# Performance work log

Hardware: AMD Instinct MI355X
Metric: run time of the kernel (lower is better)

The kernel has to match this reference:

```python
"""One inference step of a 4-layer hybrid autoregressive decoder trunk, run for a prompt group and a
sample group that share the same weights.

Each layer: the four mixing branches run in parallel on the same input h. They are gated linear
attention (GLA), sliding-window GQA with ALiBi and attention sinks, RWKV-7 time mixing, and
cross-attention into 256 memory tokens. The branches come from one combined input projection.
Each branch is projected to D_MODEL, the branches are merged by per-channel sigmoid gates, and one
output projection follows. Then the DeepNorm post-LayerNorm residual, a SwiGLU FFN, and a second
DeepNorm post-LayerNorm.

Inputs
  x_prompt   (BATCH, SEQ, D_MODEL)          prompt tokens at positions 0..SEQ-1
  x_sample   (DEC_BATCH, DEC_SEQ, D_MODEL)  new tokens at positions PAST_LEN..PAST_LEN+DEC_SEQ-1
  mem_prompt (BATCH, MEM_TOKENS, D_MODEL)   memory tokens of the prompt requests
  cache_swa_k, cache_swa_v (DEPTH, DEC_BATCH, WINDOW, SWA_KV_HEADS, SWA_HEAD_DIM)
      the last min(WINDOW, PAST_LEN) window k/v rows
  cache_mem_k, cache_mem_v (DEPTH, DEC_BATCH, MEM_TOKENS, MEM_HEADS, MEM_HEAD_DIM)
      memory keys / values
  state_gla        (DEPTH, DEC_BATCH, GLA_HEADS, GLA_DK, GLA_DV)         GLA matrix state
  state_rwkv       (DEPTH, DEC_BATCH, RWKV_HEADS, RWKV_HEAD, RWKV_HEAD)  RWKV-7 state [value, key]
  state_rwkv_shift (DEPTH, DEC_BATCH, 1, RWKV_COLS)  previous token's RWKV projected features
  followed by the per-layer weights, stacked on a leading DEPTH axis.

Output tuple
  y_prompt (BATCH, SEQ, D_MODEL), y_sample (DEC_BATCH, DEC_SEQ, D_MODEL),
  new_swa_k_prompt, new_swa_v_prompt (DEPTH, BATCH, WINDOW, SWA_KV_HEADS, SWA_HEAD_DIM),
  new_mem_k_prompt, new_mem_v_prompt (DEPTH, BATCH, MEM_TOKENS, MEM_HEADS, MEM_HEAD_DIM),
  new_gla_prompt        (DEPTH, BATCH, GLA_HEADS, GLA_DK, GLA_DV),
  new_rwkv_prompt       (DEPTH, BATCH, RWKV_HEADS, RWKV_HEAD, RWKV_HEAD),
  new_rwkv_shift_prompt (DEPTH, BATCH, 1, RWKV_COLS),
  new_swa_k_sample, new_swa_v_sample (DEPTH, DEC_BATCH, WINDOW, SWA_KV_HEADS, SWA_HEAD_DIM),
  new_gla_sample        (DEPTH, DEC_BATCH, GLA_HEADS, GLA_DK, GLA_DV),
  new_rwkv_sample       (DEPTH, DEC_BATCH, RWKV_HEADS, RWKV_HEAD, RWKV_HEAD),
  new_rwkv_shift_sample (DEPTH, DEC_BATCH, 1, RWKV_COLS)
"""
import math
import jax
import jax.numpy as jnp
from jax import lax

D_MODEL = 2048
BATCH = 2
SEQ = 4096
DEPTH = 4
DEC_BATCH = 32
DEC_SEQ = 4
PAST_LEN = 16384

N_BRANCH = 4
BRANCH_WIDTH = D_MODEL // 2
GLA_HEADS = 4
GLA_QK = BRANCH_WIDTH // 2
GLA_V = BRANCH_WIDTH
GLA_DK = GLA_QK // GLA_HEADS
GLA_DV = GLA_V // GLA_HEADS
GLA_GATE_RANK = 16
GLA_TAU = 16.0
GLA_CHUNK = 64
SWA_HEAD_DIM = 64
SWA_Q_HEADS = BRANCH_WIDTH // SWA_HEAD_DIM
SWA_KV_HEADS = 2
WINDOW = 128
SWA_BLOCK = 128
RWKV_HEAD = 64
RWKV_HEADS = BRANCH_WIDTH // RWKV_HEAD
RWKV_DECAY_RANK = 64
RWKV_A_RANK = 64
RWKV_GATE_RANK = 128
RWKV_SIZES = (BRANCH_WIDTH, BRANCH_WIDTH, BRANCH_WIDTH, RWKV_DECAY_RANK, RWKV_A_RANK, RWKV_GATE_RANK)
RWKV_COLS = 3 * BRANCH_WIDTH + RWKV_DECAY_RANK + RWKV_A_RANK + RWKV_GATE_RANK
MEM_TOKENS = 256
MEM_HEADS = 4
MEM_HEAD_DIM = BRANCH_WIDTH // MEM_HEADS
D_FF = -(-8 * D_MODEL // (3 * 256)) * 256
DEEPNORM_ALPHA = (2 * DEPTH) ** 0.25
DEEPNORM_BETA = (8 * DEPTH) ** -0.25
NEG = -1e30
IN_SIZES = (GLA_QK, GLA_QK, GLA_V, GLA_V, GLA_GATE_RANK,
            SWA_Q_HEADS * SWA_HEAD_DIM, SWA_KV_HEADS * SWA_HEAD_DIM, SWA_KV_HEADS * SWA_HEAD_DIM,
            RWKV_COLS, MEM_HEADS * MEM_HEAD_DIM, N_BRANCH * D_MODEL)


def _split(u, sizes):
    pts, acc = [], 0
    for s in sizes[:-1]:
        acc += s
        pts.append(acc)
    return jnp.split(u, pts, axis=-1)


def _heads(t, h):
    return t.reshape(t.shape[:-1] + (h, t.shape[-1] // h))


def layer_norm(x, g, b, eps=1e-5):
    xf = x.astype(jnp.float32)
    mu = xf.mean(-1, keepdims=True)
    var = jnp.mean(jnp.square(xf - mu), -1, keepdims=True)
    return ((xf - mu) * lax.rsqrt(var + eps) * g + b).astype(x.dtype)


def head_norm(o, g, b, eps):
    of = o.astype(jnp.float32)
    mu = of.mean(-1, keepdims=True)
    var = jnp.mean(jnp.square(of - mu), -1, keepdims=True)
    n = (of - mu) * lax.rsqrt(var + eps)
    return n.reshape(o.shape[:-2] + (-1,)) * g + b


def alibi_slopes():
    return 2.0 ** (-8.0 * jnp.arange(1, SWA_Q_HEADS + 1, dtype=jnp.float32) / SWA_Q_HEADS)


def sink_softmax(s, sink):
    m = jnp.maximum(s.max(-1, keepdims=True), sink)
    p = jnp.exp(s - m)
    return p / (p.sum(-1, keepdims=True) + jnp.exp(sink - m))


def gla_chunked(q, k, v, log_a, s0):
    B, L, H, _ = q.shape
    C = math.gcd(GLA_CHUNK, L)
    n = L // C

    def to_chunks(t):
        return t.reshape(B, n, C, H, t.shape[-1]).transpose(1, 0, 3, 2, 4)

    causal = jnp.tril(jnp.ones((C, C), dtype=bool))

    def step(S, inp):
        qi, ki, vi, ai = inp
        b = jnp.cumsum(ai, axis=-2)
        q_dec = qi * jnp.exp(b)
        att = jnp.einsum('bhtk,bhsk->bhts', q_dec, ki * jnp.exp(-b))
        att = jnp.where(causal, att, 0.0)
        o = jnp.einsum('bhts,bhsv->bhtv', att, vi) + jnp.einsum('bhtk,bhkv->bhtv', q_dec, S)
        b_last = b[:, :, -1:, :]
        S = (jnp.exp(b_last[:, :, 0, :])[..., None] * S
             + jnp.einsum('bhsk,bhsv->bhkv', ki * jnp.exp(b_last - b), vi))
        return S, o

    S, o = lax.scan(step, s0, (to_chunks(q), to_chunks(k), to_chunks(v), to_chunks(log_a)))
    return o.transpose(1, 0, 3, 2, 4).reshape(B, L, H, v.shape[-1]), S


def swa_banded(q, k, v, sinks):
    B, L, HQ, D = q.shape
    KV = k.shape[2]
    G = HQ // KV
    T = SWA_BLOCK
    nb = L // T
    qb = q.reshape(B, nb, T, KV, G, D)

    def with_prev(t):
        tb = t.reshape(B, nb, T, KV, D)
        prev = jnp.concatenate([jnp.zeros_like(tb[:, :1]), tb[:, :-1]], axis=1)
        return jnp.concatenate([prev, tb], axis=2)

    k2, v2 = with_prev(k), with_prev(v)
    s = jnp.einsum('bntkgd,bnskd->bnkgts', qb, k2).astype(jnp.float32) * SWA_HEAD_DIM ** -0.5
    dist = T + jnp.arange(T)[:, None] - jnp.arange(2 * T)[None, :]
    valid = (dist >= 0) & (dist <= WINDOW)
    valid = valid[None] & ((jnp.arange(nb) > 0)[:, None, None] | (jnp.arange(2 * T) >= T)[None, None, :])
    slopes = alibi_slopes().reshape(KV, G, 1, 1)
    s = jnp.where(valid[None, :, None, None], s - slopes * dist, NEG)
    p = sink_softmax(s, sinks.astype(jnp.float32).reshape(KV, G, 1, 1))
    o = jnp.einsum('bnkgts,bnskd->bntkgd', p.astype(v.dtype), v2)
    return o.reshape(B, L, HQ, D)


def swa_with_buffer(q, k, v, kbuf, vbuf, sinks):
    B, L, HQ, D = q.shape
    KV = k.shape[2]
    G = HQ // KV
    W = kbuf.shape[1]
    kc = jnp.concatenate([kbuf.astype(k.dtype), k], axis=1)
    vc = jnp.concatenate([vbuf.astype(v.dtype), v], axis=1)
    s = jnp.einsum('btkgd,bskd->bkgts', q.reshape(B, L, KV, G, D), kc).astype(jnp.float32) * SWA_HEAD_DIM ** -0.5
    dist = W + jnp.arange(L)[:, None] - jnp.arange(W + L)[None, :]
    valid = (dist >= 0) & (dist <= WINDOW)
    slopes = alibi_slopes().reshape(KV, G, 1, 1)
    s = jnp.where(valid, s - slopes * dist, NEG)
    p = sink_softmax(s, sinks.astype(jnp.float32).reshape(KV, G, 1, 1))
    o = jnp.einsum('bkgts,bskd->btkgd', p.astype(v.dtype), vc).reshape(B, L, HQ, D)
    return o, kc[:, L:], vc[:, L:]


def rwkv7_scan(r, w, k, v, kk, a, s0):
    def step(S, inp):
        rt, wt, kt, vt, kkt, at = inp
        S = (S * wt[:, :, None, :]
             - jnp.einsum('bhvk,bhk->bhv', S, kkt)[..., None] * (kkt * at)[:, :, None, :]
             + vt[..., None] * kt[:, :, None, :])
        return S, jnp.einsum('bhvk,bhk->bhv', S, rt)

    xs = tuple(t.transpose(1, 0, 2, 3) for t in (r, w, k, v, kk, a))
    S, y = lax.scan(step, s0, xs)
    return y.transpose(1, 0, 2, 3), S


def rwkv7_branch(ru, prev, s0, p):
    B, L, _ = ru.shape
    f32 = jnp.float32
    shifted = jnp.concatenate([prev.astype(ru.dtype), ru[:, :-1]], axis=1)
    xm = (ru + (shifted - ru) * p['rwkv_mu']).astype(f32)
    r, k, v, wd, ad, gd = _split(xm, RWKV_SIZES)
    log_w = -jax.nn.softplus(-(p['rwkv_w0'] + jnp.tanh(wd) @ p['rwkv_w2'])) - 0.5
    decay = jnp.exp(-jnp.exp(log_w))
    a = jax.nn.sigmoid(p['rwkv_a0'] + ad @ p['rwkv_a2'])
    g = jax.nn.sigmoid(gd) @ p['rwkv_g2']
    kk = _heads(k * p['rwkv_k_k'], RWKV_HEADS)
    kk = kk / jnp.maximum(jnp.sqrt(jnp.sum(kk * kk, axis=-1, keepdims=True)), 1e-12)
    k = k * (1.0 + (a - 1.0) * p['rwkv_k_a'])
    rh, kh, vh, ah, wh = (_heads(t, RWKV_HEADS) for t in (r, k, v, a, decay))
    y, S = rwkv7_scan(rh, wh, kh, vh, kk, ah, s0.astype(f32))
    y = head_norm(y, p['rwkv_ln_g'], p['rwkv_ln_b'], 64e-5)
    bonus = (jnp.sum(rh * kh * p['rwkv_r_k'], axis=-1, keepdims=True) * vh).reshape(B, L, BRANCH_WIDTH)
    out = (y + bonus) * g
    return out.astype(ru.dtype), S.astype(s0.dtype), ru[:, -1:]


def mem_attend(q, mk, mv):
    s = jnp.einsum('bthd,bmhd->bhtm', q, mk.astype(q.dtype)).astype(jnp.float32) * MEM_HEAD_DIM ** -0.5
    pr = jax.nn.softmax(s, axis=-1)
    return jnp.einsum('bhtm,bmhd->bthd', pr.astype(q.dtype), mv.astype(q.dtype))


def trunk_layer(h, p, mem_k, mem_v, gla_s0, rwkv_s0, rwkv_prev, swa_kbuf, swa_vbuf):
    B, L, _ = h.shape
    f32 = jnp.float32
    u = h @ p['w_in']
    gq, gk, gv, gr, ga, sq, sk, sv, ru, mq, gpre = _split(u, IN_SIZES)

    log_a = jax.nn.log_sigmoid((ga @ p['gla_a_up'] + p['gla_a_b']).astype(f32)) / GLA_TAU
    o_a, gla_s = gla_chunked(_heads(gq, GLA_HEADS).astype(f32) * GLA_DK ** -0.5,
                             _heads(gk, GLA_HEADS).astype(f32),
                             _heads(gv, GLA_HEADS).astype(f32),
                             _heads(log_a, GLA_HEADS), gla_s0.astype(f32))
    o_a = (head_norm(o_a, p['gla_norm_g'], p['gla_norm_b'], 1e-5) * jax.nn.silu(gr.astype(f32))).astype(h.dtype)

    q_b = _heads(sq, SWA_Q_HEADS)
    k_b = _heads(sk, SWA_KV_HEADS)
    v_b = _heads(sv, SWA_KV_HEADS)
    if swa_kbuf is None:
        o_b = swa_banded(q_b, k_b, v_b, p['swa_sinks'])
        new_kbuf, new_vbuf = k_b[:, L - WINDOW:], v_b[:, L - WINDOW:]
    else:
        o_b, new_kbuf, new_vbuf = swa_with_buffer(q_b, k_b, v_b, swa_kbuf, swa_vbuf, p['swa_sinks'])
    o_b = o_b.reshape(B, L, BRANCH_WIDTH).astype(h.dtype)

    o_c, rwkv_s, rwkv_last = rwkv7_branch(ru, rwkv_prev, rwkv_s0, p)

    o_m = mem_attend(_heads(mq, MEM_HEADS), mem_k, mem_v).reshape(B, L, BRANCH_WIDTH).astype(h.dtype)

    branches = jnp.stack([o_a, o_b, o_c.astype(h.dtype), o_m], axis=2)
    gate = jax.nn.sigmoid(gpre.reshape(B, L, N_BRANCH, D_MODEL) + p['gate_b'])
    merged = jnp.einsum('btnd,btnd->btd', gate, jnp.einsum('btnw,nwd->btnd', branches, p['w_branch']))
    x = layer_norm(DEEPNORM_ALPHA * h + merged @ p['w_out'], p['ln1_g'], p['ln1_b'])

    gg, uu = jnp.split(x @ p['w_gu'], 2, axis=-1)
    x = layer_norm(DEEPNORM_ALPHA * x + (jax.nn.silu(gg) * uu) @ p['w_down'], p['ln2_g'], p['ln2_b'])
    return x, new_kbuf, new_vbuf, gla_s, rwkv_s, rwkv_last


def setup_inputs(seed: int = 0) -> dict:
    key = jax.random.key(seed)
    ks = iter(jax.random.split(key, 64))
    f32 = jnp.float32

    def nrm(shape, scale=1.0):
        return jax.random.normal(next(ks), shape, f32) * scale

    def near(shape, center, noise=0.05):
        return center + nrm(shape, noise)

    beta = DEEPNORM_BETA
    win_rows = min(WINDOW, PAST_LEN)
    n_in = sum(IN_SIZES)
    return {
        'x_prompt': nrm((BATCH, SEQ, D_MODEL)),
        'x_sample': nrm((DEC_BATCH, DEC_SEQ, D_MODEL)),
        'mem_prompt': nrm((BATCH, MEM_TOKENS, D_MODEL)),
        'cache_swa_k': nrm((DEPTH, DEC_BATCH, win_rows, SWA_KV_HEADS, SWA_HEAD_DIM)),
        'cache_swa_v': nrm((DEPTH, DEC_BATCH, win_rows, SWA_KV_HEADS, SWA_HEAD_DIM)),
        'cache_mem_k': nrm((DEPTH, DEC_BATCH, MEM_TOKENS, MEM_HEADS, MEM_HEAD_DIM)),
        'cache_mem_v': nrm((DEPTH, DEC_BATCH, MEM_TOKENS, MEM_HEADS, MEM_HEAD_DIM)),
        'state_gla': nrm((DEPTH, DEC_BATCH, GLA_HEADS, GLA_DK, GLA_DV)),
        'state_rwkv': nrm((DEPTH, DEC_BATCH, RWKV_HEADS, RWKV_HEAD, RWKV_HEAD), 0.3),
        'state_rwkv_shift': nrm((DEPTH, DEC_BATCH, 1, RWKV_COLS)),
        'w_in': nrm((DEPTH, D_MODEL, n_in), D_MODEL ** -0.5),
        'gate_b': nrm((DEPTH, N_BRANCH, D_MODEL), 0.1),
        'gla_a_up': nrm((DEPTH, GLA_GATE_RANK, GLA_QK), GLA_GATE_RANK ** -0.5),
        'gla_a_b': nrm((DEPTH, GLA_QK), 0.1),
        'gla_norm_g': near((DEPTH, GLA_V), 1.0),
        'gla_norm_b': nrm((DEPTH, GLA_V), 0.02),
        'swa_sinks': nrm((DEPTH, SWA_Q_HEADS), 0.5),
        'rwkv_mu': jax.random.uniform(next(ks), (DEPTH, RWKV_COLS), f32),
        'rwkv_w0': nrm((DEPTH, BRANCH_WIDTH), 0.5),
        'rwkv_w2': nrm((DEPTH, RWKV_DECAY_RANK, BRANCH_WIDTH), RWKV_DECAY_RANK ** -0.5),
        'rwkv_a0': nrm((DEPTH, BRANCH_WIDTH), 0.1),
        'rwkv_a2': nrm((DEPTH, RWKV_A_RANK, BRANCH_WIDTH), RWKV_A_RANK ** -0.5),
        'rwkv_g2': nrm((DEPTH, RWKV_GATE_RANK, BRANCH_WIDTH), RWKV_GATE_RANK ** -0.5),
        'rwkv_k_k': near((DEPTH, BRANCH_WIDTH), 0.85),
        'rwkv_k_a': near((DEPTH, BRANCH_WIDTH), 1.0),
        'rwkv_r_k': nrm((DEPTH, RWKV_HEADS, RWKV_HEAD), 0.1),
        'rwkv_ln_g': near((DEPTH, BRANCH_WIDTH), 1.0),
        'rwkv_ln_b': nrm((DEPTH, BRANCH_WIDTH), 0.02),
        'w_mem_kv': nrm((DEPTH, D_MODEL, 2 * MEM_HEADS * MEM_HEAD_DIM), D_MODEL ** -0.5),
        'w_branch': nrm((DEPTH, N_BRANCH, BRANCH_WIDTH, D_MODEL), BRANCH_WIDTH ** -0.5 * beta),
        'w_out': nrm((DEPTH, D_MODEL, D_MODEL), D_MODEL ** -0.5 * beta),
        'ln1_g': near((DEPTH, D_MODEL), 1.0),
        'ln1_b': nrm((DEPTH, D_MODEL), 0.02),
        'w_gu': nrm((DEPTH, D_MODEL, 2 * D_FF), D_MODEL ** -0.5),
        'w_down': nrm((DEPTH, D_FF, D_MODEL), D_FF ** -0.5 * beta),
        'ln2_g': near((DEPTH, D_MODEL), 1.0),
        'ln2_b': nrm((DEPTH, D_MODEL), 0.02),
    }


def reference(x_prompt, x_sample, mem_prompt, cache_swa_k, cache_swa_v, cache_mem_k, cache_mem_v,
              state_gla, state_rwkv, state_rwkv_shift, w_in, gate_b, gla_a_up, gla_a_b, gla_norm_g,
              gla_norm_b, swa_sinks, rwkv_mu, rwkv_w0, rwkv_w2, rwkv_a0, rwkv_a2, rwkv_g2, rwkv_k_k,
              rwkv_k_a, rwkv_r_k, rwkv_ln_g, rwkv_ln_b, w_mem_kv, w_branch, w_out, ln1_g, ln1_b,
              w_gu, w_down, ln2_g, ln2_b):
    stacked = {'w_in': w_in, 'gate_b': gate_b, 'gla_a_up': gla_a_up, 'gla_a_b': gla_a_b,
               'gla_norm_g': gla_norm_g, 'gla_norm_b': gla_norm_b, 'swa_sinks': swa_sinks,
               'rwkv_mu': rwkv_mu, 'rwkv_w0': rwkv_w0, 'rwkv_w2': rwkv_w2, 'rwkv_a0': rwkv_a0,
               'rwkv_a2': rwkv_a2, 'rwkv_g2': rwkv_g2, 'rwkv_k_k': rwkv_k_k, 'rwkv_k_a': rwkv_k_a,
               'rwkv_r_k': rwkv_r_k, 'rwkv_ln_g': rwkv_ln_g, 'rwkv_ln_b': rwkv_ln_b,
               'w_mem_kv': w_mem_kv, 'w_branch': w_branch, 'w_out': w_out, 'ln1_g': ln1_g,
               'ln1_b': ln1_b, 'w_gu': w_gu, 'w_down': w_down, 'ln2_g': ln2_g, 'ln2_b': ln2_b}
    bp = x_prompt.shape[0]
    yp, ys = x_prompt, x_sample
    p_swk, p_swv, p_mk, p_mv, p_gla, p_rw, p_rs = [], [], [], [], [], [], []
    s_swk, s_swv, s_gla, s_rw, s_rs = [], [], [], [], []
    for l in range(DEPTH):
        p = {name: arr[l] for name, arr in stacked.items()}
        mk, mv = jnp.split(mem_prompt @ p['w_mem_kv'], 2, axis=-1)
        mk, mv = _heads(mk, MEM_HEADS), _heads(mv, MEM_HEADS)
        gla0 = jnp.zeros((bp, GLA_HEADS, GLA_DK, GLA_DV), jnp.float32)
        rwkv0 = jnp.zeros((bp, RWKV_HEADS, RWKV_HEAD, RWKV_HEAD), jnp.float32)
        prev0 = jnp.zeros((bp, 1, RWKV_COLS), x_prompt.dtype)
        yp, kb, vb, gs, rs, rl = trunk_layer(yp, p, mk, mv, gla0, rwkv0, prev0, None, None)
        p_swk.append(kb); p_swv.append(vb); p_mk.append(mk); p_mv.append(mv)
        p_gla.append(gs); p_rw.append(rs); p_rs.append(rl)
        ys, kb, vb, gs, rs, rl = trunk_layer(ys, p, cache_mem_k[l], cache_mem_v[l], state_gla[l],
                                            state_rwkv[l], state_rwkv_shift[l],
                                            cache_swa_k[l], cache_swa_v[l])
        s_swk.append(kb); s_swv.append(vb); s_gla.append(gs); s_rw.append(rs); s_rs.append(rl)
    return (yp, ys,
            jnp.stack(p_swk), jnp.stack(p_swv), jnp.stack(p_mk), jnp.stack(p_mv),
            jnp.stack(p_gla), jnp.stack(p_rw), jnp.stack(p_rs),
            jnp.stack(s_swk), jnp.stack(s_swv), jnp.stack(s_gla), jnp.stack(s_rw), jnp.stack(s_rs))
```

## Files before the change

### kernel.hip

```cpp
#include <hip/hip_runtime.h>
#include <cstdio>
#include <cstdint>
#include <cstring>

#define LAS __attribute__((address_space(3)))
typedef unsigned short bf16_t;
typedef short bf16x8 __attribute__((ext_vector_type(8)));
typedef float f32x4 __attribute__((ext_vector_type(4)));
typedef float f32x2 __attribute__((ext_vector_type(2)));
typedef unsigned u32x4 __attribute__((ext_vector_type(4)));
typedef unsigned u32x2 __attribute__((ext_vector_type(2)));

constexpr int DM = 2048, NL = 4;
constexpr int PB = 2, PS = 4096, MP = PB * PS;
constexpr int SB = 32, SS = 4, MS = SB * SS;
constexpr int MT = MP + MS;
constexpr int MPAD = 8448;
constexpr int NIN = 16912, NINP = 17152;
constexpr int U_GQ = 0, U_GK = 512, U_GV = 1024, U_GR = 2048, U_GA = 3072, U_SQ = 3328, U_SK = 4352, U_SV = 4480, U_RU = 4608, U_MQ = 7936, U_GP = 8960;
constexpr int RWC = 3328, BW = 1024, DFF = 5632, MEMT = 256;
constexpr float ALPHA = 1.681792830507429f;

constexpr size_t O_YP = 0;
constexpr size_t O_YS = O_YP + (size_t)MP * DM;
constexpr size_t O_SWKP = O_YS + (size_t)MS * DM;
constexpr size_t O_SWVP = O_SWKP + (size_t)NL * PB * 128 * 128;
constexpr size_t O_MKP = O_SWVP + (size_t)NL * PB * 128 * 128;
constexpr size_t O_MVP = O_MKP + (size_t)NL * PB * 256 * 1024;
constexpr size_t O_GLAP = O_MVP + (size_t)NL * PB * 256 * 1024;
constexpr size_t O_RWP = O_GLAP + (size_t)NL * PB * 4 * 128 * 256;
constexpr size_t O_RSP = O_RWP + (size_t)NL * PB * 16 * 64 * 64;
constexpr size_t O_SWKS = O_RSP + (size_t)NL * PB * RWC;
constexpr size_t O_SWVS = O_SWKS + (size_t)NL * SB * 128 * 128;
constexpr size_t O_GLAS = O_SWVS + (size_t)NL * SB * 128 * 128;
constexpr size_t O_RWS = O_GLAS + (size_t)NL * SB * 4 * 128 * 256;
constexpr size_t O_RSS = O_RWS + (size_t)NL * SB * 16 * 64 * 64;
constexpr size_t O_END = O_RSS + (size_t)NL * SB * RWC;
static_assert(O_END == 52881408, "output size");

constexpr size_t al256(size_t x) { return (x + 255) & ~(size_t)255; }
constexpr size_t WS_CTL = 0;
constexpr size_t WS_WIN = 65536;
constexpr size_t WS_WMEM = WS_WIN + (size_t)NL * NINP * DM * 2;
constexpr size_t WS_WBR = WS_WMEM + (size_t)NL * DM * DM * 2;
constexpr size_t WS_WOUT = WS_WBR + (size_t)NL * 4 * DM * BW * 2;
constexpr size_t WS_WGU = WS_WOUT + (size_t)NL * DM * DM * 2;
constexpr size_t WS_WDN = WS_WGU + (size_t)NL * 2 * DFF * DM * 2;
constexpr size_t WS_HF = WS_WDN + (size_t)NL * DM * DFF * 2;
constexpr size_t WS_HB = WS_HF + (size_t)MPAD * DM * 4;
constexpr size_t WS_U = WS_HB + (size_t)MPAD * DM * 2;
constexpr size_t WS_BR = WS_U + (size_t)MPAD * NINP * 2;
constexpr size_t WS_MG = WS_BR + (size_t)4 * MPAD * BW * 2;
constexpr size_t WS_MGB = WS_MG + (size_t)MPAD * DM * 4;
constexpr size_t WS_Y = WS_MGB + (size_t)MPAD * DM * 2;
constexpr size_t WS_X1F = WS_Y + (size_t)MPAD * DM * 4;
constexpr size_t WS_X1B = WS_X1F + (size_t)MPAD * DM * 4;
constexpr size_t WS_ACT = WS_X1B + (size_t)MPAD * DM * 2;
constexpr size_t WS_MEMB = WS_ACT + (size_t)MPAD * DFF * 2;
constexpr size_t WS_MKB = WS_MEMB + (size_t)512 * DM * 2;
constexpr size_t WS_MVT = WS_MKB + (size_t)NL * 512 * 1024 * 2;
constexpr size_t WS_SC = WS_MVT + (size_t)NL * 8 * 256 * 256 * 2;
constexpr size_t WS_PB = WS_SC + (size_t)8 * 4096 * 256 * 4;
constexpr size_t WS_RW = WS_PB + (size_t)8 * 4096 * 256 * 2;
constexpr size_t RW_ARR = (size_t)MPAD * BW * 4;
constexpr int GL_NCH = 512 + 128;
constexpr size_t WS_GLQD = WS_RW + 8 * RW_ARR;
constexpr size_t WS_GLKH = WS_GLQD + (size_t)GL_NCH * 8192 * 2;
constexpr size_t WS_GLE = WS_GLKH + (size_t)GL_NCH * 8192 * 2;
constexpr size_t WS_GLVT = WS_GLE + (size_t)GL_NCH * 4096 * 2;
constexpr size_t WS_GLGC = WS_GLVT + (size_t)GL_NCH * 16384 * 2;
constexpr int RB_NCH = PB * 16 * 256 + SB * 16;
constexpr int RB_EL = 9216;
constexpr int RB_QP = 4608, RB_KHP = 5760, RB_VT = 7296, RB_EP = 8832;
constexpr size_t WS_RB = WS_GLGC + (size_t)GL_NCH * 128 * 4;
constexpr size_t WS_RAW = WS_RB + (size_t)RB_NCH * RB_EL * 2;
constexpr size_t WS_LRW = WS_RAW + (size_t)2 * MPAD * BW * 2;
constexpr size_t WS_END = WS_LRW + (size_t)NL * 16 * 64 * 256 * 2;

__device__ __forceinline__ float bf2f(bf16_t b) { return __uint_as_float(((unsigned)b) << 16); }
typedef __bf16 bf16v2_t __attribute__((ext_vector_type(2)));
__device__ __forceinline__ unsigned pk2(float lo, float hi) { const f32x2 v = {lo, hi}; return __builtin_bit_cast(unsigned, __builtin_convertvector(v, bf16v2_t)); }
__device__ __forceinline__ bf16_t f2bf(float f) { return (bf16_t)(pk2(f, 0.f) & 0xffffu); }
__device__ __forceinline__ float wave_sum(float v) {
#pragma unroll
    for (int o = 32; o > 0; o >>= 1) v += __shfl_xor(v, o, 64);
    return v;
}
__device__ __forceinline__ float wave_max(float v) {
#pragma unroll
    for (int o = 32; o > 0; o >>= 1) v = fmaxf(v, __shfl_xor(v, o, 64));
    return v;
}
__device__ __forceinline__ float sigmoidf_(float x) { return 1.0f / (1.0f + __expf(-x)); }
__device__ __forceinline__ float softplusf_(float x) { return fmaxf(x, 0.f) + log1pf(__expf(-fabsf(x))); }
__device__ __forceinline__ float softplus_fast(float x) { return fmaxf(x, 0.f) + __logf(1.0f + __expf(-fabsf(x))); }
__device__ __forceinline__ float tanh_fast(float x) { return 1.0f - 2.0f / (1.0f + __expf(2.0f * x)); }

namespace pg8 {
constexpr int BM = 256, BK = 64, HALF = 128, HTB = HALF * BK * 2, STAGE_BYTES = 8 * HTB, NXCD = 8, WGM = 8;
__host__ __device__ __forceinline__ int lds_byte(int r, int c) { const int st = (r >> 4) * 2 + (c >> 5), rr = r & 15, cc = c & 31, ob = rr * 64 + cc * 2; return st * 1024 + (ob ^ (((ob >> 9) & 1) << 5)); }
__host__ __device__ __forceinline__ void stage_rc(int b, int& R, int& C) { const int st = b / 1024, sb = b % 1024, swz = sb ^ (((sb >> 9) & 1) << 5); R = (st >> 1) * 16 + swz / 64; C = (st & 1) * 32 + (swz % 64) / 2; }
__host__ __device__ __forceinline__ int perm32(int rho) { const int n = rho >> 4, i = rho & 15; return 8 * (i >> 2) + 4 * n + (i & 3); }

struct Unit { int pm, pn, z; };
template <int LDA_, int LDB_, int K_, int NM_, int NN_, int NZ_ = 1, int NZH_ = 1, bool ZINNER_ = false, long ZSAB_ = 0, long ZSAH_ = 0, long ZSBB_ = 0, long ZSBH_ = 0>
struct Gemm {
    static constexpr int LDA = LDA_, LDB = LDB_, K = K_, NM = NM_, NN = NN_, NZ = NZ_, NZH = NZH_; static constexpr bool ZINNER = ZINNER_;
    const bf16_t* A; const bf16_t* B; int G, c;
    __device__ __forceinline__ bool next(int i, Unit& u) const {
        constexpr int nt = NM * NN; int L, z;
        if (ZINNER) { const int it = i / NZ; z = i - it * NZ; const long LL = (long)it * G + c; if (LL >= nt) return false; L = (int)LL; }
        else { const long LL = (long)i * G + c; if (LL >= (long)nt * NZ) return false; z = (int)(LL / nt); L = (int)(LL - (long)z * nt); }
        int wgid = L; { constexpr int q = nt / NXCD, r = nt % NXCD; const int xcd = wgid % NXCD, off = wgid / NXCD; wgid = (xcd < r ? xcd * (q + 1) : r * (q + 1) + (xcd - r) * q) + off; }
        constexpr int nig = WGM * NN; const int gid = wgid / nig, fm = gid * WGM, gsz = (NM - fm) < WGM ? (NM - fm) : WGM;
        u.pm = fm + ((wgid % nig) % gsz); u.pn = (wgid % nig) / gsz; u.z = z; return true;
    }
    __device__ __forceinline__ const char* a_base(const Unit& u) const { const int zb = u.z / NZH, zh = u.z - zb * NZH; return (const char*)(A + zb * ZSAB_ + zh * ZSAH_ + (long)u.pm * BM * LDA); }
    __device__ __forceinline__ const char* b_base(const Unit& u) const { const int zb = u.z / NZH, zh = u.z - zb * NZH; return (const char*)(B + zb * ZSBB_ + zh * ZSBH_ + (long)u.pn * BM * LDB); }
};

template <class GT, class Epi, bool ALIGN_EPI = true, bool SP2 = true>
__device__ __forceinline__ void gemm_phase(LAS unsigned char* lds, const int tid, const GT& g, const Epi& E) {
    const int wid = __builtin_amdgcn_readfirstlane(tid >> 6), lane = tid & 63, wr = wid >> 2, wc = wid & 3, fr = lane & 15, fq = lane >> 4;
    constexpr int nt = GT::K / BK;
    unsigned voffA[2], voffB[2];
#pragma unroll
    for (int i = 0; i < 2; ++i) { int R, C; stage_rc(tid * 16 + i * 8192, R, C); const int Rb = Epi::PERM ? ((R & ~31) + perm32(R & 31)) : R;
        voffA[i] = (unsigned)(R * GT::LDA + C) * 2u; voffB[i] = (unsigned)(Rb * GT::LDB + C) * 2u; }
    constexpr size_t kstep = (size_t)(BK * 2);
    constexpr size_t hstepA = (size_t)HALF * GT::LDA * 2, hstepB = (size_t)HALF * GT::LDB * 2;
    const unsigned ldsw = (unsigned)wid * 1024u;
    const int aoff = lds_byte(wr * 64 + fr, fq * 8), boff = lds_byte(wc * 32 + fr, fq * 8);
#define PG8_SA(b, h) (((b) * 2 + (h)) * HTB)
#define PG8_SB(b, h) ((4 + (b) * 2 + (h)) * HTB)
#define PG8_STAGE(bufoff, gbase, voff) do { _Pragma("unroll") for (int _i = 0; _i < 2; ++_i) \
        __builtin_amdgcn_global_load_lds((const unsigned*)((const char*)(gbase) + (voff)[_i]), (LAS unsigned*)(lds + (bufoff) + ldsw + _i * 8192), 16, 0, 0); } while (0)
#define PG8_LDA(dst, b, h) do { _Pragma("unroll") for (int m = 0; m < 4; ++m) _Pragma("unroll") for (int k = 0; k < 2; ++k) dst[m][k] = *(const LAS bf16x8*)(lds + PG8_SA(b, h) + aoff + m * 2048 + k * 1024); } while (0)
#define PG8_LDB(dst, b, h) do { _Pragma("unroll") for (int n = 0; n < 2; ++n) _Pragma("unroll") for (int k = 0; k < 2; ++k) dst[n][k] = *(const LAS bf16x8*)(lds + PG8_SB(b, h) + boff + n * 2048 + k * 1024); } while (0)
#define PG8_MMA(ai, bj, At, Bt) do { __builtin_amdgcn_s_setprio(1); _Pragma("unroll") for (int m = 0; m < 4; ++m) _Pragma("unroll") for (int n = 0; n < 2; ++n) _Pragma("unroll") for (int k = 0; k < 2; ++k) \
        acc[ai][bj][m][n] = __builtin_amdgcn_mfma_f32_16x16x32_bf16(Bt[n][k], At[m][k], acc[ai][bj][m][n], 0, 0, 0); __builtin_amdgcn_s_setprio(0); } while (0)
#define PG8_WAIT_V(n) asm volatile("s_waitcnt vmcnt(" #n ")" ::: "memory")
#define PG8_WAIT_L(n) asm volatile("s_waitcnt lgkmcnt(" #n ")" ::: "memory")
#define PG8_BAR __builtin_amdgcn_s_barrier()
#define PG8_SCHED __builtin_amdgcn_sched_barrier(0)
    Unit cur, nxt; int ui = 0;
    if (!g.next(0, cur)) return;
    f32x4 acc[2][2][4][2];
#pragma unroll
    for (int a = 0; a < 2; ++a)
#pragma unroll
        for (int b = 0; b < 2; ++b)
#pragma unroll
            for (int m = 0; m < 4; ++m)
#pragma unroll
                for (int n = 0; n < 2; ++n) acc[a][b][m][n] = (f32x4){0.f, 0.f, 0.f, 0.f};
    bf16x8 At[4][2], B0[2][2], B1[2][2];
    const char* cA = g.a_base(cur); const char* cB = g.b_base(cur);
    if constexpr (SP2) {
        PG8_STAGE(PG8_SB(0, 0), cB, voffB); PG8_STAGE(PG8_SB(0, 1), cB + hstepB, voffB); PG8_STAGE(PG8_SA(0, 0), cA, voffA); PG8_STAGE(PG8_SA(0, 1), cA + hstepA, voffA);
        if (wr == 1) PG8_BAR;
        PG8_WAIT_V(2); PG8_BAR;
        PG8_STAGE(PG8_SB(1, 0), cB + kstep, voffB); PG8_STAGE(PG8_SA(1, 0), cA + kstep, voffA); PG8_STAGE(PG8_SB(1, 1), cB + hstepB + kstep, voffB);
        PG8_WAIT_V(6); PG8_BAR;
    } else {
        PG8_STAGE(PG8_SB(0, 0), cB, voffB); PG8_STAGE(PG8_SA(0, 0), cA, voffA); PG8_STAGE(PG8_SB(0, 1), cB + hstepB, voffB); PG8_STAGE(PG8_SA(0, 1), cA + hstepA, voffA);
        if (wr == 1) PG8_BAR;
        PG8_WAIT_V(4); PG8_BAR;
        PG8_STAGE(PG8_SB(1, 0), cB + kstep, voffB); PG8_STAGE(PG8_SA(1, 0), cA + kstep, voffA); PG8_STAGE(PG8_SB(1, 1), cB + hstepB + kstep, voffB);
        PG8_WAIT_V(6); PG8_BAR;
    }
    for (;;) {
        const bool has_next = g.next(ui + 1, nxt);
        const char* nA = has_next ? g.a_base(nxt) : cA; const char* nB = has_next ? g.b_base(nxt) : cB;
#pragma unroll 1
        for (int t = 0; t < nt; t += 2) {
            const bool last = (t == nt - 2);
            const char* a1 = cA + (size_t)(t + 1) * kstep;
            const char* a2 = last ? nA : cA + (size_t)(t + 2) * kstep; const char* b2 = last ? nB : cB + (size_t)(t + 2) * kstep;
            const char* a3 = a2 + kstep; const char* b3 = b2 + kstep;
            if constexpr (SP2) {
            PG8_LDB(B0, 0, 0); PG8_LDB(B1, 0, 1); PG8_SCHED; PG8_LDA(At, 0, 0); PG8_STAGE(PG8_SA(1, 1), a1 + hstepA, voffA);
            PG8_WAIT_V(8); PG8_WAIT_L(0); PG8_BAR; PG8_MMA(0, 0, At, B0); PG8_MMA(0, 1, At, B1); PG8_BAR; PG8_SCHED;
            PG8_LDA(At, 0, 1); PG8_STAGE(PG8_SB(0, 0), b2, voffB); PG8_STAGE(PG8_SB(0, 1), b2 + hstepB, voffB); PG8_STAGE(PG8_SA(0, 0), a2, voffA);
            PG8_WAIT_V(8); PG8_WAIT_L(0); PG8_BAR; PG8_MMA(1, 0, At, B0); PG8_MMA(1, 1, At, B1); PG8_BAR; PG8_SCHED;
            PG8_LDB(B0, 1, 0); PG8_LDB(B1, 1, 1); PG8_SCHED; PG8_LDA(At, 1, 0); PG8_STAGE(PG8_SA(0, 1), a2 + hstepA, voffA);
            PG8_WAIT_V(8); PG8_WAIT_L(0); PG8_BAR; PG8_MMA(0, 0, At, B0); PG8_MMA(0, 1, At, B1); PG8_BAR; PG8_SCHED;
            PG8_LDA(At, 1, 1); PG8_STAGE(PG8_SB(1, 0), b3, voffB); PG8_STAGE(PG8_SB(1, 1), b3 + hstepB, voffB); PG8_STAGE(PG8_SA(1, 0), a3, voffA);
            PG8_WAIT_V(8); PG8_WAIT_L(0); PG8_BAR; PG8_MMA(1, 0, At, B0); PG8_MMA(1, 1, At, B1); PG8_BAR; PG8_SCHED;
            } else {
            PG8_LDB(B0, 0, 0); PG8_SCHED; PG8_LDA(At, 0, 0); PG8_STAGE(PG8_SA(1, 1), a1 + hstepA, voffA);
            PG8_WAIT_L(8); PG8_BAR; PG8_WAIT_L(0); PG8_MMA(0, 0, At, B0); PG8_BAR; PG8_SCHED;
            PG8_LDB(B1, 0, 1); PG8_STAGE(PG8_SB(0, 0), b2, voffB);
            PG8_BAR; PG8_WAIT_L(0); PG8_MMA(0, 1, At, B1); PG8_BAR;
            PG8_LDA(At, 0, 1); PG8_STAGE(PG8_SA(0, 0), a2, voffA);
            PG8_BAR; PG8_WAIT_L(0); PG8_MMA(1, 0, At, B0); PG8_BAR; PG8_SCHED;
            PG8_STAGE(PG8_SB(0, 1), b2 + hstepB, voffB);
            PG8_WAIT_V(6); PG8_BAR; PG8_MMA(1, 1, At, B1); PG8_BAR;
            PG8_LDB(B0, 1, 0); PG8_SCHED; PG8_LDA(At, 1, 0); PG8_STAGE(PG8_SA(0, 1), a2 + hstepA, voffA);
            PG8_WAIT_L(8); PG8_BAR; PG8_WAIT_L(0); PG8_MMA(0, 0, At, B0); PG8_BAR; PG8_SCHED;
            PG8_LDB(B1, 1, 1); PG8_STAGE(PG8_SB(1, 0), b3, voffB);
            PG8_BAR; PG8_WAIT_L(0); PG8_MMA(0, 1, At, B1); PG8_BAR;
            PG8_LDA(At, 1, 1); PG8_STAGE(PG8_SA(1, 0), a3, voffA);
            PG8_BAR; PG8_WAIT_L(0); PG8_MMA(1, 0, At, B0); PG8_BAR; PG8_SCHED;
            PG8_STAGE(PG8_SB(1, 1), b3 + hstepB, voffB);
            PG8_WAIT_V(6); PG8_BAR; PG8_MMA(1, 1, At, B1); PG8_BAR;
            }
        }
        if constexpr (ALIGN_EPI) { if (wr == 0) PG8_BAR; }
        E(acc, cur, wr, wc, fr, fq);
        if (!has_next) break;
#pragma unroll
        for (int a = 0; a < 2; ++a)
#pragma unroll
            for (int b = 0; b < 2; ++b)
#pragma unroll
                for (int m = 0; m < 4; ++m)
#pragma unroll
                    for (int n = 0; n < 2; ++n) acc[a][b][m][n] = (f32x4){0.f, 0.f, 0.f, 0.f};
        cur = nxt; cA = nA; cB = nB; ++ui;
        if constexpr (ALIGN_EPI) { if (wr == 1) PG8_BAR; }
    }
    PG8_WAIT_V(0);
    if constexpr (!ALIGN_EPI) { if (wr == 0) PG8_BAR; }
    PG8_BAR;
#undef PG8_SA
#undef PG8_SB
#undef PG8_STAGE
#undef PG8_LDA
#undef PG8_LDB
#undef PG8_MMA
#undef PG8_WAIT_V
#undef PG8_WAIT_L
#undef PG8_BAR
#undef PG8_SCHED
}

struct EpiBf16 {
    static constexpr bool PERM = true;
    bf16_t* O; long zs; int ldc, pad;
    __device__ __forceinline__ void operator()(const f32x4 (&acc)[2][2][4][2], const Unit& u, int wr, int wc, int fr, int fq) const {
        const int row0 = u.pm * BM + wr * 64 + fr, col0 = u.pn * BM + wc * 32 + 8 * fq; bf16_t* base = O + (long)u.z * zs;
#pragma unroll
        for (int ai = 0; ai < 2; ++ai)
#pragma unroll
            for (int m = 0; m < 4; ++m) { bf16_t* rowp = base + (size_t)(row0 + ai * HALF + m * 16) * ldc + col0;
#pragma unroll
                for (int bj = 0; bj < 2; ++bj) { const f32x4 v0 = acc[ai][bj][m][0], v1 = acc[ai][bj][m][1];
                    u32x4 w; w.x = pk2(v0[0], v0[1]); w.y = pk2(v0[2], v0[3]); w.z = pk2(v1[0], v1[1]); w.w = pk2(v1[2], v1[3]);
                    *(u32x4*)(rowp + bj * HALF) = w; } }
    }
};
struct EpiMem {
    static constexpr bool PERM = false;
    float* outK; float* outV; bf16_t* kb; bf16_t* vt;
    __device__ __forceinline__ void operator()(const f32x4 (&acc)[2][2][4][2], const Unit& u, int wr, int wc, int fr, int fq) const {
        const int row0 = u.pm * BM + wr * 64 + fr, col0 = u.pn * BM + wc * 32 + 4 * fq;
#pragma unroll
        for (int ai = 0; ai < 2; ++ai)
#pragma unroll
            for (int m = 0; m < 4; ++m) { const int row = row0 + ai * HALF + m * 16;
#pragma unroll
                for (int bj = 0; bj < 2; ++bj)
#pragma unroll
                    for (int n = 0; n < 2; ++n) { const int col = col0 + bj * HALF + n * 16; const f32x4 v = acc[ai][bj][m][n];
                        if (col < 1024) { *(f32x4*)(outK + ((size_t)u.z * 512 + row) * 1024 + col) = v;
                            u32x2 w; w.x = pk2(v[0], v[1]); w.y = pk2(v[2], v[3]); *(u32x2*)(kb + ((size_t)u.z * 512 + row) * 1024 + col) = w; }
                        else { const int c = col - 1024; *(f32x4*)(outV + ((size_t)u.z * 512 + row) * 1024 + c) = v;
                            const int b = row >> 8, mm = row & 255, h = c >> 8, d = c & 255; bf16_t* p = vt + ((((size_t)u.z * 2 + b) * 4 + h) * 256 + d) * 256 + mm;
                            p[0] = f2bf(v[0]); p[256] = f2bf(v[1]); p[512] = f2bf(v[2]); p[768] = f2bf(v[3]); } } }
    }
};
struct EpiMerge {
    static constexpr bool PERM = false;
    float* MG; bf16_t* MGB; const bf16_t* U; const float* gate_b;
    __device__ __forceinline__ void operator()(const f32x4 (&acc)[2][2][4][2], const Unit& u, int wr, int wc, int fr, int fq) const {
        const int row0 = u.pm * BM + wr * 64 + fr, col0 = u.pn * BM + wc * 32 + 4 * fq;
#pragma unroll
        for (int ai = 0; ai < 2; ++ai)
#pragma unroll
            for (int m = 0; m < 4; ++m) { const int row = row0 + ai * HALF + m * 16;
#pragma unroll
                for (int bj = 0; bj < 2; ++bj)
#pragma unroll
                    for (int n = 0; n < 2; ++n) { const int col = col0 + bj * HALF + n * 16; const f32x4 v = acc[ai][bj][m][n];
                        const u32x2 gp = *(const u32x2*)(U + (size_t)row * NINP + U_GP + u.z * DM + col); const f32x4 gb = *(const f32x4*)(gate_b + u.z * DM + col);
                        f32x4 gt; gt[0] = sigmoidf_(__uint_as_float(gp.x << 16) + gb[0]); gt[1] = sigmoidf_(__uint_as_float(gp.x & 0xffff0000u) + gb[1]);
                        gt[2] = sigmoidf_(__uint_as_float(gp.y << 16) + gb[2]); gt[3] = sigmoidf_(__uint_as_float(gp.y & 0xffff0000u) + gb[3]);
                        float* mp = MG + (size_t)row * DM + col; f32x4 r = gt * v;
                        if (u.z > 0) r += *(const f32x4*)mp;
                        if (u.z < 3) *(f32x4*)mp = r;
                        else { u32x2 w; w.x = pk2(r[0], r[1]); w.y = pk2(r[2], r[3]); *(u32x2*)(MGB + (size_t)row * DM + col) = w; } } }
    }
};
struct EpiRes {
    static constexpr bool PERM = false;
    const float* R; float* Y;
    __device__ __forceinline__ void operator()(const f32x4 (&acc)[2][2][4][2], const Unit& u, int wr, int wc, int fr, int fq) const {
        const int row0 = u.pm * BM + wr * 64 + fr, col0 = u.pn * BM + wc * 32 + 4 * fq;
#pragma unroll
        for (int ai = 0; ai < 2; ++ai)
#pragma unroll
            for (int m = 0; m < 4; ++m) { const size_t ro = (size_t)(row0 + ai * HALF + m * 16) * DM + col0;
#pragma unroll
                for (int bj = 0; bj < 2; ++bj)
#pragma unroll
                    for (int n = 0; n < 2; ++n) { const size_t o = ro + bj * HALF + n * 16; *(f32x4*)(Y + o) = *(const f32x4*)(R + o) * ALPHA + acc[ai][bj][m][n]; } }
    }
};
struct EpiSwiGLU {
    static constexpr bool PERM = true;
    bf16_t* O;
    __device__ __forceinline__ void operator()(const f32x4 (&acc)[2][2][4][2], const Unit& u, int wr, int wc, int fr, int fq) const {
        const int row0 = u.pm * BM + wr * 64 + fr, col0 = u.pn * HALF + wc * 32 + 8 * fq;
#pragma unroll
        for (int ai = 0; ai < 2; ++ai)
#pragma unroll
            for (int m = 0; m < 4; ++m) { bf16_t* rowp = O + (size_t)(row0 + ai * HALF + m * 16) * DFF + col0;
                float r[8];
#pragma unroll
                for (int n = 0; n < 2; ++n)
#pragma unroll
                    for (int j = 0; j < 4; ++j) { const float gg = acc[ai][0][m][n][j], uu = acc[ai][1][m][n][j]; r[n * 4 + j] = gg * sigmoidf_(gg) * uu; }
                u32x4 w; w.x = pk2(r[0], r[1]); w.y = pk2(r[2], r[3]); w.z = pk2(r[4], r[5]); w.w = pk2(r[6], r[7]);
                *(u32x4*)rowp = w; }
    }
};
struct EpiScore {
    static constexpr bool PERM = false;
    float* SC;
    __device__ __forceinline__ void operator()(const f32x4 (&acc)[2][2][4][2], const Unit& u, int wr, int wc, int fr, int fq) const {
        const int row0 = u.pm * BM + wr * 64 + fr, col0 = wc * 32 + 4 * fq; float* base = SC + (size_t)u.z * 4096 * 256;
#pragma unroll
        for (int ai = 0; ai < 2; ++ai)
#pragma unroll
            for (int m = 0; m < 4; ++m) { float* rowp = base + (size_t)(row0 + ai * HALF + m * 16) * 256 + col0;
#pragma unroll
                for (int bj = 0; bj < 2; ++bj)
#pragma unroll
                    for (int n = 0; n < 2; ++n) *(f32x4*)(rowp + bj * HALF + n * 16) = acc[ai][bj][m][n] * 0.0625f; }
    }
};
struct EpiPV {
    static constexpr bool PERM = true;
    bf16_t* O;
    __device__ __forceinline__ void operator()(const f32x4 (&acc)[2][2][4][2], const Unit& u, int wr, int wc, int fr, int fq) const {
        const int b = u.z >> 2, h = u.z & 3; const int row0 = b * PS + u.pm * BM + wr * 64 + fr, col0 = h * 256 + wc * 32 + 8 * fq;
#pragma unroll
        for (int ai = 0; ai < 2; ++ai)
#pragma unroll
            for (int m = 0; m < 4; ++m) { bf16_t* rowp = O + (size_t)(row0 + ai * HALF + m * 16) * BW + col0;
#pragma unroll
                for (int bj = 0; bj < 2; ++bj) { const f32x4 v0 = acc[ai][bj][m][0], v1 = acc[ai][bj][m][1];
                    u32x4 w; w.x = pk2(v0[0], v0[1]); w.y = pk2(v0[2], v0[3]); w.z = pk2(v1[0], v1[1]); w.w = pk2(v1[2], v1[3]);
                    *(u32x4*)(rowp + bj * HALF) = w; } }
    }
};
}


#define XB_TMO      128
#define XB_XCNT(j)  (256  + 64 * (j))
#define XB_XSUB(j)  (1280 + 64 * (j))
#define XB_XGEN(j)  (2304 + 64 * (j))
#define XB_TOP      3328
#define XB_TOPGEN   3392
#define XCD_BAR_WORDS 3456
#define XB_SPIN_CAP (1u << 18)
__device__ __forceinline__ unsigned xb_ld(unsigned* p)              { return __hip_atomic_load(p, __ATOMIC_RELAXED, __HIP_MEMORY_SCOPE_AGENT); }
__device__ __forceinline__ unsigned xb_add(unsigned* p, unsigned v) { return __hip_atomic_fetch_add(p, v, __ATOMIC_RELAXED, __HIP_MEMORY_SCOPE_AGENT); }
__device__ __forceinline__ unsigned xb_xcc_id() { return (unsigned)__builtin_amdgcn_s_getreg((3 << 11) | 20) & 0xFu; }
#define XB_SPIN(cond, bar) do { unsigned _sp = 0; while (cond) { __builtin_amdgcn_s_sleep(1); \
    if ((++_sp & 255u) == 0u) { if (xb_ld(&(bar)[XB_TMO])) break; if (_sp > XB_SPIN_CAP) { atomicAdd(&(bar)[XB_TMO], 1u); break; } } } } while (0)
struct XcdBarrier { unsigned* bar; unsigned x; volatile LAS unsigned* st; };
__device__ __forceinline__ XcdBarrier xcd_barrier_post(unsigned* bar, volatile LAS unsigned* st) {
    XcdBarrier b; b.bar = bar; b.x = xb_xcc_id(); b.st = st;
    if (threadIdx.x == 0) (void)xb_add(&bar[XB_XCNT(b.x)], 1u);
    return b;
}
__device__ __forceinline__ void xcd_barrier_complete(unsigned* bar, unsigned x, unsigned& nloc, unsigned& nx) {
    const unsigned G = gridDim.x * gridDim.y * gridDim.z;
    unsigned sum, cnt, mine, sp = 0u;
    for (;;) {
        sum = 0u; cnt = 0u; mine = 0u;
#pragma unroll
        for (unsigned j = 0; j < 16; ++j) { const unsigned c = xb_ld(&bar[XB_XCNT(j)]); sum += c; cnt += (c > 0u) ? 1u : 0u; mine = (j == x) ? c : mine; }
        if (sum == G) break;
        __builtin_amdgcn_s_sleep(1);
        if ((++sp & 255u) == 0u) { if (xb_ld(&bar[XB_TMO])) break; if (sp > XB_SPIN_CAP) { atomicAdd(&bar[XB_TMO], 1u); break; } }
    }
    nloc = mine > 0u ? mine : 1u; nx = cnt > 0u ? cnt : 1u;
}
__device__ __forceinline__ void xcd_barrier(const XcdBarrier& b) {
    asm volatile("s_waitcnt vmcnt(0)" ::: "memory");
    __syncthreads();
    if (threadIdx.x == 0) {
        unsigned* bar = b.bar;
        __builtin_amdgcn_s_waitcnt(0);
        unsigned nloc = b.st[0], nx = b.st[1];
        if (nloc == 0u) { xcd_barrier_complete(bar, b.x, nloc, nx); b.st[0] = nloc; b.st[1] = nx; }
        const unsigned old = xb_add(&bar[XB_XSUB(b.x)], 1u);
        const unsigned gen = old / nloc;
        if (old + 1u == (gen + 1u) * nloc) {
            __builtin_amdgcn_fence(__ATOMIC_RELEASE, "agent");
            asm volatile("s_waitcnt vmcnt(0)" ::: "memory");
            const unsigned og = xb_add(&bar[XB_TOP], 1u);
            const unsigned tg = og / nx;
            if (og + 1u == (tg + 1u) * nx) xb_add(&bar[XB_TOPGEN], 1u);
            else XB_SPIN(xb_ld(&bar[XB_TOPGEN]) == tg, bar);
            __builtin_amdgcn_fence(__ATOMIC_ACQUIRE, "agent");
            xb_add(&bar[XB_XGEN(b.x)], 1u);
            asm volatile("s_waitcnt vmcnt(0)" ::: "memory");
        } else {
            XB_SPIN(xb_ld(&bar[XB_XGEN(b.x)]) == gen, bar);
            __builtin_amdgcn_fence(__ATOMIC_ACQUIRE, "agent");
            asm volatile("s_waitcnt vmcnt(0)" ::: "memory");
        }
    }
    __syncthreads();
}

struct Ctx { int tid, lane, wave, bid, G; LAS unsigned char* lds; };
__device__ __forceinline__ Ctx fresh(const Ctx& c0) { Ctx c; c.wave = c0.wave; c.bid = c0.bid; c.G = c0.G; c.lds = c0.lds; asm volatile("" : "+s"(c.bid), "+s"(c.G), "+s"(c.wave));
    int lane = (int)__builtin_amdgcn_mbcnt_hi(~0u, __builtin_amdgcn_mbcnt_lo(~0u, 0u)); asm volatile("" : "+v"(lane)); c.lane = lane; c.tid = c.wave * 64 + lane; return c; }

__device__ __forceinline__ int colmap(int mode, int n) {
    if (mode == 1) return n < 3088 ? n : (n < 3328 ? -1 : n - 240);
    if (mode == 2) { const int t = n >> 8, j = n & 255; return j < 128 ? t * 128 + j : DFF + t * 128 + (j - 128); }
    return n;
}
__device__ __forceinline__ void wprep_load(f32x4 (&rg)[8], const float* __restrict__ src, int K, int Nsrc, int Ndst, int mode, size_t sbs, int item, int tid) {
    const int nx = Ndst / 256, ny = K / 64; const int bx = item % nx, by = (item / nx) % ny, bz = item / (nx * ny);
    const int tx = tid & 63, ty = tid >> 6, cm = colmap(mode, bx * 256 + tx * 4); const float* s = src + (size_t)bz * sbs + (size_t)(by * 64 + ty) * Nsrc + cm;
#pragma unroll
    for (int i = 0; i < 8; ++i) rg[i] = cm >= 0 ? *(const f32x4*)(s + (size_t)(8 * i) * Nsrc) : (f32x4){0.f, 0.f, 0.f, 0.f};
}
__device__ __forceinline__ void ph_wprep(const Ctx& c, const float* __restrict__ src, bf16_t* __restrict__ dst, int K, int Nsrc, int Ndst, int mode, int nbatch, size_t sbs, size_t dbs) {
    LAS float* tile = (LAS float*)c.lds;
    const int nx = Ndst / 256, ny = K / 64, total = nx * ny * nbatch;
    const int tid = c.tid, tx = tid & 63, ty = tid >> 6, n = tid >> 1, kh = tid & 1;
    f32x4 rg[8];
    int item = c.bid;
    if (item < total) wprep_load(rg, src, K, Nsrc, Ndst, mode, sbs, item, tid);
    for (; item < total; item += c.G) {
        __syncthreads();
#pragma unroll
        for (int i = 0; i < 8; ++i) *(LAS f32x4*)(tile + (ty + 8 * i) * 260 + tx * 4) = rg[i];
        __syncthreads();
        const int bx = item % nx, by = (item / nx) % ny, bz = item / (nx * ny);
        if (item + c.G < total) wprep_load(rg, src, K, Nsrc, Ndst, mode, sbs, item + c.G, tid);
        bf16_t* d = dst + (size_t)bz * dbs + (size_t)(bx * 256 + n) * K + by * 64 + kh * 32;
#pragma unroll
        for (int g = 0; g < 4; ++g) { unsigned p[4];
#pragma unroll
            for (int e = 0; e < 4; ++e) p[e] = pk2(tile[(kh * 32 + g * 8 + 2 * e) * 260 + n], tile[(kh * 32 + g * 8 + 2 * e + 1) * 260 + n]);
            *(u32x4*)(d + g * 8) = (u32x4){p[0], p[1], p[2], p[3]}; }
    }
    __syncthreads();
}
__device__ __forceinline__ void ph_xprep(const Ctx& c, const float* __restrict__ xp, const float* __restrict__ xs, const float* __restrict__ mem, float* __restrict__ HF, bf16_t* __restrict__ HB, bf16_t* __restrict__ MEMB) {
    const size_t nH = (size_t)MPAD * DM / 4, nM = (size_t)512 * DM / 4;
    for (size_t i4 = (size_t)c.bid * 512 + c.tid; i4 < nH + nM; i4 += (size_t)c.G * 512) {
        if (i4 < nH) {
            const size_t e = i4 * 4; f32x4 v = (f32x4){0.f, 0.f, 0.f, 0.f};
            if (e < (size_t)MP * DM) v = *(const f32x4*)(xp + e); else if (e < (size_t)MT * DM) v = *(const f32x4*)(xs + (e - (size_t)MP * DM));
            *(f32x4*)(HF + e) = v; u32x2 w; w.x = pk2(v[0], v[1]); w.y = pk2(v[2], v[3]); *(u32x2*)(HB + e) = w;
        } else {
            const size_t e = (i4 - nH) * 4; const f32x4 v = *(const f32x4*)(mem + e); u32x2 w; w.x = pk2(v[0], v[1]); w.y = pk2(v[2], v[3]); *(u32x2*)(MEMB + e) = w;
        }
    }
}
__device__ __forceinline__ void ph_ln(const Ctx& c, const float* __restrict__ Y, const float* __restrict__ g, const float* __restrict__ b, float* __restrict__ XF, bf16_t* __restrict__ XB, float* __restrict__ OUT, int nrows, int nout) {
    const int lane = c.lane;
    for (int row = c.bid * 8 + c.wave; row < nrows; row += c.G * 8) {
        const float* y = Y + (size_t)row * DM; f32x4 v[8]; float s = 0.f;
#pragma unroll
        for (int j = 0; j < 8; ++j) { v[j] = *(const f32x4*)(y + j * 256 + lane * 4); s += (v[j][0] + v[j][1]) + (v[j][2] + v[j][3]); }
        const float mean = wave_sum(s) * (1.0f / DM); float q = 0.f;
#pragma unroll
        for (int j = 0; j < 8; ++j) { const f32x4 d = v[j] - mean; q += (d[0] * d[0] + d[1] * d[1]) + (d[2] * d[2] + d[3] * d[3]); }
        const float rstd = rsqrtf(wave_sum(q) * (1.0f / DM) + 1e-5f);
#pragma unroll
        for (int j = 0; j < 8; ++j) { const int cc = j * 256 + lane * 4; const f32x4 gg = *(const f32x4*)(g + cc), bb = *(const f32x4*)(b + cc);
            const f32x4 o = (v[j] - mean) * rstd * gg + bb; const size_t off = (size_t)row * DM + cc;
            *(f32x4*)(XF + off) = o; u32x2 w; w.x = pk2(o[0], o[1]); w.y = pk2(o[2], o[3]); *(u32x2*)(XB + off) = w;
            if (OUT != nullptr && row < nout) *(f32x4*)(OUT + off) = o; }
    }
}
__device__ __forceinline__ void ph_softmax256(const Ctx& c, const float* __restrict__ SC, bf16_t* __restrict__ P, int nrows) {
    const int lane = c.lane;
    for (int row = c.bid * 8 + c.wave; row < nrows; row += c.G * 8) {
        const f32x4 v = *(const f32x4*)(SC + (size_t)row * 256 + lane * 4);
        const float mx = wave_max(fmaxf(fmaxf(v[0], v[1]), fmaxf(v[2], v[3])));
        f32x4 e; e[0] = __expf(v[0] - mx); e[1] = __expf(v[1] - mx); e[2] = __expf(v[2] - mx); e[3] = __expf(v[3] - mx);
        const float inv = 1.0f / wave_sum((e[0] + e[1]) + (e[2] + e[3]));
        u32x2 w; w.x = pk2(e[0] * inv, e[1] * inv); w.y = pk2(e[2] * inv, e[3] * inv); *(u32x2*)(P + (size_t)row * 256 + lane * 4) = w;
    }
}
__device__ __forceinline__ void ph_copy_outs(const Ctx& c, const bf16_t* __restrict__ U, const float* __restrict__ ck, const float* __restrict__ cv, float* __restrict__ out, int layer) {
    constexpr int nA = PB * 128 * 128, nB = SB * 128 * 128, nC = PB * RWC, nD = SB * RWC;
    for (int i = c.bid * 512 + c.tid; i < nA + nB + nC + nD; i += c.G * 512) {
        if (i < nA) { const int b = i / 16384, j = (i >> 7) & 127, cc = i & 127; const size_t ur = (size_t)(b * PS + PS - 128 + j) * NINP;
            out[O_SWKP + (size_t)layer * nA + i] = bf2f(U[ur + U_SK + cc]); out[O_SWVP + (size_t)layer * nA + i] = bf2f(U[ur + U_SV + cc]); continue; }
        int k = i - nA;
        if (k < nB) { const int sq = k / 16384, j = (k >> 7) & 127, cc = k & 127; float kv, vv;
            if (j < 124) { const size_t o = ((size_t)sq * 128 + j + 4) * 128 + cc; kv = ck[o]; vv = cv[o]; }
            else { const size_t ur = (size_t)(MP + sq * SS + j - 124) * NINP; kv = bf2f(U[ur + U_SK + cc]); vv = bf2f(U[ur + U_SV + cc]); }
            out[O_SWKS + (size_t)layer * nB + k] = kv; out[O_SWVS + (size_t)layer * nB + k] = vv; continue; }
        k -= nB;
        if (k < nC) { const int b = k / RWC, cc = k - b * RWC; out[O_RSP + (size_t)layer * nC + k] = bf2f(U[(size_t)(b * PS + PS - 1) * NINP + U_RU + cc]); continue; }
        k -= nC;
        { const int sq = k / RWC, cc = k - sq * RWC; out[O_RSS + (size_t)layer * nD + k] = bf2f(U[(size_t)(MP + sq * SS + SS - 1) * NINP + U_RU + cc]); }
    }
}

__device__ __forceinline__ void seq_info(int sq, int& row0, int& L) { if (sq < PB) { row0 = sq * PS; L = PS; } else { row0 = MP + (sq - PB) * SS; L = SS; } }

__device__ __forceinline__ void ph_gla_naive(const Ctx& c, const bf16_t* __restrict__ U, const float* __restrict__ s0, const float* __restrict__ a_up, const float* __restrict__ a_b,
                                             const float* __restrict__ ng, const float* __restrict__ nb, bf16_t* __restrict__ OB, float* __restrict__ outP, float* __restrict__ outS) {
    LAS float* qs = (LAS float*)c.lds;
    LAS float* ks = qs + 16 * 128; LAS float* as = ks + 16 * 128; LAS float* os = as + 16 * 128;
    const int kh = c.tid >> 8, vt = c.tid & 255, lane = c.lane;
    for (int u = c.bid; u < (PB + SB) * 4; u += c.G) {
        const int sq = u >> 2, h = u & 3;
        int row0, L; seq_info(sq, row0, L);
        float S[64];
        if (sq >= PB) { const float* p = s0 + (((size_t)(sq - PB) * 4 + h) * 128 + kh * 64) * 256 + vt;
#pragma unroll
            for (int kk = 0; kk < 64; ++kk) S[kk] = p[(size_t)kk * 256]; }
        else {
#pragma unroll
            for (int kk = 0; kk < 64; ++kk) S[kk] = 0.f; }
        for (int t0 = 0; t0 < L; t0 += 16) {
            const int nT = (L - t0) < 16 ? (L - t0) : 16;
            for (int idx = c.tid; idx < nT * 128; idx += 512) {
                const int tt = idx >> 7, kk = idx & 127; const bf16_t* ur = U + (size_t)(row0 + t0 + tt) * NINP;
                qs[idx] = bf2f(ur[U_GQ + h * 128 + kk]) * 0.08838834764831845f; ks[idx] = bf2f(ur[U_GK + h * 128 + kk]);
                float x = a_b[h * 128 + kk];
#pragma unroll
                for (int r = 0; r < 16; ++r) x += bf2f(ur[U_GA + r]) * a_up[r * 512 + h * 128 + kk];
                const float ls = (fminf(x, 0.f) - log1pf(__expf(-fabsf(x)))) * (1.0f / 16.0f);
                as[idx] = __expf(ls);
            }
            __syncthreads();
            for (int tt = 0; tt < nT; ++tt) {
                const float v = bf2f(U[(size_t)(row0 + t0 + tt) * NINP + U_GV + h * 256 + vt]); float o = 0.f; const int lb = tt * 128 + kh * 64;
#pragma unroll
                for (int kk = 0; kk < 64; ++kk) { S[kk] = as[lb + kk] * S[kk] + ks[lb + kk] * v; o += qs[lb + kk] * S[kk]; }
                os[(kh * 16 + tt) * 256 + vt] = o;
            }
            __syncthreads();
            for (int tt = c.wave; tt < nT; tt += 8) {
                float x[4]; float s = 0.f;
#pragma unroll
                for (int j = 0; j < 4; ++j) { x[j] = os[tt * 256 + lane + 64 * j] + os[(16 + tt) * 256 + lane + 64 * j]; s += x[j]; }
                const float mean = wave_sum(s) * (1.0f / 256.0f); float q = 0.f;
#pragma unroll
                for (int j = 0; j < 4; ++j) { const float d = x[j] - mean; q += d * d; }
                const float rstd = rsqrtf(wave_sum(q) * (1.0f / 256.0f) + 1e-5f);
                const size_t row = (size_t)(row0 + t0 + tt);
#pragma unroll
                for (int j = 0; j < 4; ++j) { const int cc = h * 256 + lane + 64 * j; const float n = (x[j] - mean) * rstd * ng[cc] + nb[cc];
                    const float gr = bf2f(U[row * NINP + U_GR + cc]); OB[row * BW + cc] = f2bf(n * gr * sigmoidf_(gr)); }
            }
            __syncthreads();
        }
        float* op = (sq < PB ? outP + (((size_t)sq * 4 + h) * 128 + kh * 64) * 256 : outS + (((size_t)(sq - PB) * 4 + h) * 128 + kh * 64) * 256) + vt;
#pragma unroll
        for (int kk = 0; kk < 64; ++kk) op[(size_t)kk * 256] = S[kk];
    }
}

__device__ __forceinline__ f32x4 mma16(bf16x8 x, bf16x8 y, f32x4 c) { return __builtin_amdgcn_mfma_f32_16x16x32_bf16(x, y, c, 0, 0, 0); }
__device__ __forceinline__ bf16x8 pack_acc(const f32x4& a, const f32x4& b) {
    u32x4 p; p.x = pk2(a[0], a[1]); p.y = pk2(a[2], a[3]); p.z = pk2(b[0], b[1]); p.w = pk2(b[2], b[3]); return __builtin_bit_cast(bf16x8, p);
}
__device__ __forceinline__ void gla_chunk_info(int u, int& row0, int& ntok, int& h) {
    if (u < 512) { const int b = u >> 8; h = (u >> 6) & 3; row0 = b * PS + (u & 63) * 64; ntok = 64; }
    else { const int s = u - 512; h = s & 3; row0 = MP + (s >> 2) * SS; ntok = SS; }
}
__device__ __forceinline__ void ph_gla_pre(const Ctx& c, const bf16_t* __restrict__ U, const float* __restrict__ a_up, const float* __restrict__ a_b,
                                           bf16_t* __restrict__ QD, bf16_t* __restrict__ KHT, bf16_t* __restrict__ EE, bf16_t* __restrict__ VT, float* __restrict__ GC) {
    LAS float* ga_l = (LAS float*)c.lds;
    LAS float* tot = ga_l + 64 * 16;
    LAS bf16_t* Qd_l = (LAS bf16_t*)(tot + 4 * 128);
    LAS bf16_t* Kn_l = Qd_l + 64 * 136;
    LAS bf16_t* v_l = Kn_l + 64 * 136;
    LAS bf16_t* qr_l = v_l + 64 * 264;
    LAS bf16_t* kr_l = qr_l + 64 * 136;
    const int tid = c.tid, lane = c.lane, r = lane & 15, q = lane >> 4, w = c.wave;
    for (int u = c.bid; u < GL_NCH; u += c.G) {
        int row0, ntok, h; gla_chunk_info(u, row0, ntok, h);
        for (int i = tid; i < 64 * 16; i += 512) { const int t = i >> 4, rr = i & 15; ga_l[i] = t < ntok ? bf2f(U[(size_t)(row0 + t) * NINP + U_GA + rr]) : 0.f; }
        for (int i = tid; i < 64 * 32; i += 512) { const int t = i >> 5, c8 = i & 31; u32x4 vv = (u32x4){0u, 0u, 0u, 0u};
            if (t < ntok) vv = *(const u32x4*)(U + (size_t)(row0 + t) * NINP + U_GV + h * 256 + c8 * 8);
            *(LAS u32x4*)(v_l + t * 264 + c8 * 8) = vv; }
        for (int i = tid; i < 64 * 16; i += 512) { const int t = i >> 4, c8 = i & 15; u32x4 qv = (u32x4){0u, 0u, 0u, 0u}, kv = qv;
            if (t < ntok) { const bf16_t* ur = U + (size_t)(row0 + t) * NINP + h * 128 + c8 * 8; qv = *(const u32x4*)(ur + U_GQ); kv = *(const u32x4*)(ur + U_GK); }
            *(LAS u32x4*)(qr_l + t * 136 + c8 * 8) = qv; *(LAS u32x4*)(kr_l + t * 136 + c8 * 8) = kv; }
        __syncthreads();
        const int kk = tid & 127, tq = tid >> 7;
        float cum[16];
        { float aup[16];
#pragma unroll
          for (int rr = 0; rr < 16; ++rr) aup[rr] = a_up[rr * 512 + h * 128 + kk];
          const float ab = a_b[h * 128 + kk]; float run = 0.f;
#pragma unroll
          for (int j = 0; j < 16; ++j) { const int t = tq * 16 + j; float x = ab;
#pragma unroll
              for (int rr = 0; rr < 16; ++rr) x += ga_l[t * 16 + rr] * aup[rr];
              const float la = t < ntok ? (fminf(x, 0.f) - __logf(1.0f + __expf(-fabsf(x)))) * (1.0f / 16.0f) : 0.f;
              run += la; cum[j] = run; }
          tot[tq * 128 + kk] = run; }
        __syncthreads();
        { float prefix = 0.f, bC = 0.f;
#pragma unroll
          for (int g = 0; g < 4; ++g) { const float tv = tot[g * 128 + kk]; bC += tv; if (g < tq) prefix += tv; }
          unsigned khp[8];
#pragma unroll
          for (int j = 0; j < 16; j += 2) { float kh2[2];
#pragma unroll
              for (int e = 0; e < 2; ++e) { const int t = tq * 16 + j + e; const float b = prefix + cum[j + e]; const float qv = bf2f(qr_l[t * 136 + kk]), kv = bf2f(kr_l[t * 136 + kk]);
                  Qd_l[t * 136 + kk] = f2bf(qv * __expf(b) * 0.08838834764831845f); Kn_l[t * 136 + kk] = f2bf(kv * __expf(-b)); kh2[e] = kv * __expf(bC - b); }
              khp[j >> 1] = pk2(kh2[0], kh2[1]); }
          bf16_t* kp = KHT + (size_t)u * 8192 + kk * 64 + tq * 16;
          *(u32x4*)kp = (u32x4){khp[0], khp[1], khp[2], khp[3]}; *(u32x4*)(kp + 8) = (u32x4){khp[4], khp[5], khp[6], khp[7]};
          if (tq == 0) GC[(size_t)u * 128 + kk] = __expf(bC); }
        __syncthreads();
        { const int tb = w >> 1;
#pragma unroll
          for (int e = 0; e < 2; ++e) { const int ib = (w & 1) * 2 + e; f32x4 d = (f32x4){0.f, 0.f, 0.f, 0.f};
              if (ib <= tb) {
#pragma unroll
                  for (int ks = 0; ks < 4; ++ks) d = mma16(*(const LAS bf16x8*)(Kn_l + (ib * 16 + r) * 136 + ks * 32 + q * 8), *(const LAS bf16x8*)(Qd_l + (tb * 16 + r) * 136 + ks * 32 + q * 8), d); }
              const int t = tb * 16 + r, i0 = ib * 16 + q * 4;
#pragma unroll
              for (int jj = 0; jj < 4; ++jj) if (i0 + jj > t) d[jj] = 0.f;
              u32x2 o; o.x = pk2(d[0], d[1]); o.y = pk2(d[2], d[3]); *(u32x2*)(EE + (size_t)u * 4096 + t * 64 + i0) = o; } }
        for (int i = tid; i < 64 * 16; i += 512) { const int t = i >> 4, c8 = i & 15; *(u32x4*)(QD + (size_t)u * 8192 + t * 128 + c8 * 8) = *(const LAS u32x4*)(Qd_l + t * 136 + c8 * 8); }
        { const int val = tid & 255, th = tid >> 8;
#pragma unroll
          for (int tg = 0; tg < 4; ++tg) { const int t0 = th * 32 + tg * 8; unsigned p4[4];
#pragma unroll
              for (int e = 0; e < 4; ++e) p4[e] = (unsigned)v_l[(t0 + 2 * e) * 264 + val] | ((unsigned)v_l[(t0 + 2 * e + 1) * 264 + val] << 16);
              *(u32x4*)(VT + (size_t)u * 16384 + val * 64 + t0) = (u32x4){p4[0], p4[1], p4[2], p4[3]}; } }
        __syncthreads();
    }
}
struct GlaStage { u32x4 qd[2], kh[2], e, vt, gc; };
__device__ __forceinline__ void gla_stage_load(GlaStage& s, const bf16_t* __restrict__ QD, const bf16_t* __restrict__ KHT, const bf16_t* __restrict__ EE, const bf16_t* __restrict__ VT, const float* __restrict__ GC,
                                               int ch, int sl, int tid) {
    const bf16_t* qp = QD + (size_t)ch * 8192 + tid * 8; s.qd[0] = *(const u32x4*)qp; s.qd[1] = *(const u32x4*)(qp + 4096);
    const bf16_t* kp = KHT + (size_t)ch * 8192 + tid * 8; s.kh[0] = *(const u32x4*)kp; s.kh[1] = *(const u32x4*)(kp + 4096);
    s.e = *(const u32x4*)(EE + (size_t)ch * 4096 + tid * 8);
    s.vt = *(const u32x4*)(VT + (size_t)ch * 16384 + sl * 4096 + tid * 8);
    if (tid < 32) s.gc = *(const u32x4*)(GC + (size_t)ch * 128 + tid * 4);
}
constexpr int GS_KH = 8704, GS_E = 17920, GS_VT = 22528, GS_GC = 27136, GS_EL = 27392;
__device__ __forceinline__ void gla_stage_store(const GlaStage& s, LAS bf16_t* b, int tid) {
    *(LAS u32x4*)(b + (tid >> 4) * 136 + (tid & 15) * 8) = s.qd[0]; *(LAS u32x4*)(b + (32 + (tid >> 4)) * 136 + (tid & 15) * 8) = s.qd[1];
    *(LAS u32x4*)(b + GS_KH + (tid >> 3) * 72 + (tid & 7) * 8) = s.kh[0]; *(LAS u32x4*)(b + GS_KH + (64 + (tid >> 3)) * 72 + (tid & 7) * 8) = s.kh[1];
    *(LAS u32x4*)(b + GS_E + (tid >> 3) * 72 + (tid & 7) * 8) = s.e; *(LAS u32x4*)(b + GS_VT + (tid >> 3) * 72 + (tid & 7) * 8) = s.vt;
    if (tid < 32) *(LAS u32x4*)(b + GS_GC + tid * 8) = s.gc;
}
__device__ __forceinline__ void ph_gla_seq(const Ctx& c, int boff, const bf16_t* __restrict__ QD, const bf16_t* __restrict__ KHT, const bf16_t* __restrict__ EE, const bf16_t* __restrict__ VT, const float* __restrict__ GC,
                                           const float* __restrict__ s0, float* __restrict__ outP, float* __restrict__ outS, bf16_t* __restrict__ OB) {
    LAS bf16_t* stg = (LAS bf16_t*)c.lds;
    LAS bf16_t* T_l = stg + 2 * GS_EL;
    const int tid = c.tid, lane = c.lane, r = lane & 15, q = lane >> 4, w = c.wave;
    for (int u = (c.bid - boff + c.G) % c.G; u < 32 + 512; u += c.G) {
        int h, sl, nch, ch0, row0, ntok; const float* sp = nullptr; float* op;
        if (u < 32) { const int b = u >> 4; h = (u >> 2) & 3; sl = u & 3; nch = 64; ch0 = (b * 4 + h) * 64; row0 = b * PS; ntok = 64; op = outP + (size_t)(b * 4 + h) * 32768; }
        else { const int s = u - 32, sq = s >> 4; h = (s >> 2) & 3; sl = s & 3; nch = 1; ch0 = 512 + sq * 4 + h; row0 = MP + sq * SS; ntok = SS; sp = s0 + (size_t)(sq * 4 + h) * 32768; op = outS + (size_t)(sq * 4 + h) * 32768; }
        f32x4 acc[4];
#pragma unroll
        for (int vb = 0; vb < 4; ++vb)
#pragma unroll
            for (int jj = 0; jj < 4; ++jj) acc[vb][jj] = sp ? sp[(size_t)(w * 16 + q * 4 + jj) * 256 + sl * 64 + vb * 16 + r] : 0.f;
        GlaStage R0, R1, R2;
        gla_stage_load(R0, QD, KHT, EE, VT, GC, ch0, sl, tid);
        if (1 < nch) gla_stage_load(R1, QD, KHT, EE, VT, GC, ch0 + 1, sl, tid);
        if (2 < nch) gla_stage_load(R2, QD, KHT, EE, VT, GC, ch0 + 2, sl, tid);
        __syncthreads();
        gla_stage_store(R0, stg, tid);
        if (3 < nch) gla_stage_load(R0, QD, KHT, EE, VT, GC, ch0 + 3, sl, tid);
#define GLA_STEP(ci, RN) do { \
            LAS bf16_t* Tb = T_l + ((ci) & 1) * 64 * 136; const LAS bf16_t* sb = stg + ((ci) & 1) * GS_EL; \
            _Pragma("unroll") for (int vb = 0; vb < 4; ++vb) { u32x2 o; o.x = pk2(acc[vb][0], acc[vb][1]); o.y = pk2(acc[vb][2], acc[vb][3]); *(LAS u32x2*)(Tb + (vb * 16 + r) * 136 + w * 16 + q * 4) = o; } \
            __syncthreads(); \
            if ((ci) + 1 < nch) { gla_stage_store(RN, stg + (((ci) + 1) & 1) * GS_EL, tid); if ((ci) + 4 < nch) gla_stage_load(RN, QD, KHT, EE, VT, GC, ch0 + (ci) + 4, sl, tid); } \
            { const int rb = w >> 1, t = rb * 16 + r; bf16x8 qf[4], ef[2]; \
              _Pragma("unroll") for (int ks = 0; ks < 4; ++ks) qf[ks] = *(const LAS bf16x8*)(sb + (rb * 16 + r) * 136 + ks * 32 + q * 8); \
              _Pragma("unroll") for (int ks = 0; ks < 2; ++ks) ef[ks] = *(const LAS bf16x8*)(sb + GS_E + (rb * 16 + r) * 72 + ks * 32 + q * 8); \
              _Pragma("unroll") for (int e2 = 0; e2 < 2; ++e2) { const int cb = (w & 1) * 2 + e2; f32x4 y = (f32x4){0.f, 0.f, 0.f, 0.f}; \
                  _Pragma("unroll") for (int ks = 0; ks < 4; ++ks) y = mma16(*(const LAS bf16x8*)(Tb + (cb * 16 + r) * 136 + ks * 32 + q * 8), qf[ks], y); \
                  _Pragma("unroll") for (int ks = 0; ks < 2; ++ks) y = mma16(*(const LAS bf16x8*)(sb + GS_VT + (cb * 16 + r) * 72 + ks * 32 + q * 8), ef[ks], y); \
                  if (t < ntok) { u32x2 o; o.x = pk2(y[0], y[1]); o.y = pk2(y[2], y[3]); *(u32x2*)(OB + (size_t)(row0 + (ci) * 64 + t) * BW + h * 256 + sl * 64 + cb * 16 + q * 4) = o; } } } \
            { const f32x4 gcv = *(const LAS f32x4*)((const LAS float*)(sb + GS_GC) + w * 16 + q * 4); bf16x8 kf[2]; \
              _Pragma("unroll") for (int ks = 0; ks < 2; ++ks) kf[ks] = *(const LAS bf16x8*)(sb + GS_KH + (w * 16 + r) * 72 + ks * 32 + q * 8); \
              _Pragma("unroll") for (int vb = 0; vb < 4; ++vb) { acc[vb] = acc[vb] * gcv; \
                  _Pragma("unroll") for (int ks = 0; ks < 2; ++ks) acc[vb] = mma16(kf[ks], *(const LAS bf16x8*)(sb + GS_VT + (vb * 16 + r) * 72 + ks * 32 + q * 8), acc[vb]); } } \
        } while (0)
#pragma unroll 1
        for (int ci = 0; ci < nch; ci += 3) {
            GLA_STEP(ci, R1);
            if (ci + 1 < nch) GLA_STEP(ci + 1, R2);
            if (ci + 2 < nch) GLA_STEP(ci + 2, R0);
        }
#undef GLA_STEP
#pragma unroll
        for (int vb = 0; vb < 4; ++vb)
#pragma unroll
            for (int jj = 0; jj < 4; ++jj) op[(size_t)(w * 16 + q * 4 + jj) * 256 + sl * 64 + vb * 16 + r] = acc[vb][jj];
        __syncthreads();
    }
}
__device__ __forceinline__ void ph_gla_fin(const Ctx& c, const bf16_t* __restrict__ U, const float* __restrict__ ng, const float* __restrict__ nb, const bf16_t* __restrict__ RAW, bf16_t* __restrict__ OB) {
    const int lane = c.lane;
    for (int i = c.bid * 8 + c.wave; i < MT * 4; i += c.G * 8) {
        const int row = i >> 2, h = i & 3, cc = h * 256 + lane * 4; bf16_t* p = OB + (size_t)row * BW + cc;
        const u32x2 raw = *(const u32x2*)(RAW + (size_t)row * BW + cc); float x[4] = {__uint_as_float(raw.x << 16), __uint_as_float(raw.x & 0xffff0000u), __uint_as_float(raw.y << 16), __uint_as_float(raw.y & 0xffff0000u)};
        const float mean = wave_sum((x[0] + x[1]) + (x[2] + x[3])) * (1.0f / 256.0f); float qq = 0.f;
#pragma unroll
        for (int j = 0; j < 4; ++j) { const float d = x[j] - mean; qq += d * d; }
        const float rstd = rsqrtf(wave_sum(qq) * (1.0f / 256.0f) + 1e-5f);
        const u32x2 gp = *(const u32x2*)(U + (size_t)row * NINP + U_GR + cc); const float gr[4] = {__uint_as_float(gp.x << 16), __uint_as_float(gp.x & 0xffff0000u), __uint_as_float(gp.y << 16), __uint_as_float(gp.y & 0xffff0000u)};
        const f32x4 gg = *(const f32x4*)(ng + cc), bb = *(const f32x4*)(nb + cc); float o[4];
#pragma unroll
        for (int j = 0; j < 4; ++j) o[j] = ((x[j] - mean) * rstd * gg[j] + bb[j]) * gr[j] * sigmoidf_(gr[j]);
        u32x2 ov; ov.x = pk2(o[0], o[1]); ov.y = pk2(o[2], o[3]); *(u32x2*)p = ov;
    }
}

__device__ __forceinline__ void unpack8(const u32x4 w, float (&x)[8]) {
    x[0] = __uint_as_float(w.x << 16); x[1] = __uint_as_float(w.x & 0xffff0000u); x[2] = __uint_as_float(w.y << 16); x[3] = __uint_as_float(w.y & 0xffff0000u);
    x[4] = __uint_as_float(w.z << 16); x[5] = __uint_as_float(w.z & 0xffff0000u); x[6] = __uint_as_float(w.w << 16); x[7] = __uint_as_float(w.w & 0xffff0000u);
}
template <bool ISBF> __device__ __forceinline__ void swa_step(const float (&q)[32], float (&acc)[32], float& m, float& l, const void* kp, const void* vp, float slope, float dist) {
    float s = 0.f;
#pragma unroll
    for (int j = 0; j < 4; ++j) { float x[8];
        if (ISBF) unpack8(*(const u32x4*)((const bf16_t*)kp + j * 8), x);
        else { const f32x4 a = *(const f32x4*)((const float*)kp + j * 8), b = *(const f32x4*)((const float*)kp + j * 8 + 4); x[0] = a[0]; x[1] = a[1]; x[2] = a[2]; x[3] = a[3]; x[4] = b[0]; x[5] = b[1]; x[6] = b[2]; x[7] = b[3]; }
#pragma unroll
        for (int d = 0; d < 8; ++d) s += q[j * 8 + d] * x[d]; }
    s += __shfl_xor(s, 1, 64);
    s = s * 0.125f - slope * dist;
    const float mn = fmaxf(m, s), cc = __expf(m - mn), p = __expf(s - mn);
    l = l * cc + p;
#pragma unroll
    for (int j = 0; j < 4; ++j) { float x[8];
        if (ISBF) unpack8(*(const u32x4*)((const bf16_t*)vp + j * 8), x);
        else { const f32x4 a = *(const f32x4*)((const float*)vp + j * 8), b = *(const f32x4*)((const float*)vp + j * 8 + 4); x[0] = a[0]; x[1] = a[1]; x[2] = a[2]; x[3] = a[3]; x[4] = b[0]; x[5] = b[1]; x[6] = b[2]; x[7] = b[3]; }
#pragma unroll
        for (int d = 0; d < 8; ++d) acc[j * 8 + d] = acc[j * 8 + d] * cc + p * x[d]; }
    m = mn;
}
__device__ __forceinline__ void ph_swa_naive(const Ctx& c, const bf16_t* __restrict__ U, const float* __restrict__ ck, const float* __restrict__ cv, const float* __restrict__ sinks, bf16_t* __restrict__ OB) {
    for (int gid = c.bid * 512 + c.tid; gid < MS * 32; gid += c.G * 512) {
        const int dh = gid & 1, h = (gid >> 1) & 15, row = MP + (gid >> 5), kvh = h >> 3, co = kvh * 64 + dh * 32;
        float q[32], acc[32];
#pragma unroll
        for (int j = 0; j < 4; ++j) { float x[8]; unpack8(*(const u32x4*)(U + (size_t)row * NINP + U_SQ + h * 64 + dh * 32 + j * 8), x);
#pragma unroll
            for (int d = 0; d < 8; ++d) { q[j * 8 + d] = x[d]; acc[j * 8 + d] = 0.f; } }
        const float slope = exp2f(-0.5f * (float)(h + 1)); float m = sinks[h], l = 1.0f;
        if (row < MP) {
            const int t = row % PS, base = row - t, lo = t - 128 < 0 ? 0 : t - 128;
            for (int s = lo; s <= t; ++s) { const bf16_t* ur = U + (size_t)(base + s) * NINP;
                swa_step<true>(q, acc, m, l, ur + U_SK + co, ur + U_SV + co, slope, (float)(t - s)); }
        } else {
            const int sq = (row - MP) / SS, i = (row - MP) % SS;
            for (int idx = i; idx <= 128 + i; ++idx) {
                if (idx < 128) { const size_t o = ((size_t)sq * 128 + idx) * 128 + co; swa_step<false>(q, acc, m, l, ck + o, cv + o, slope, (float)(128 + i - idx)); }
                else { const bf16_t* ur = U + (size_t)(MP + sq * SS + idx - 128) * NINP; swa_step<true>(q, acc, m, l, ur + U_SK + co, ur + U_SV + co, slope, (float)(128 + i - idx)); }
            }
        }
        const float inv = 1.0f / l; bf16_t* op = OB + (size_t)row * BW + h * 64 + dh * 32;
#pragma unroll
        for (int j = 0; j < 4; ++j) { u32x4 w; w.x = pk2(acc[j * 8] * inv, acc[j * 8 + 1] * inv); w.y = pk2(acc[j * 8 + 2] * inv, acc[j * 8 + 3] * inv);
            w.z = pk2(acc[j * 8 + 4] * inv, acc[j * 8 + 5] * inv); w.w = pk2(acc[j * 8 + 6] * inv, acc[j * 8 + 7] * inv); *(u32x4*)(op + j * 8) = w; }
    }
}

__device__ __forceinline__ void ph_rwkv_prep(const Ctx& c, const bf16_t* __restrict__ U, const float* __restrict__ shift, const float* __restrict__ mu, const float* __restrict__ w0, const float* __restrict__ w2,
                                             const float* __restrict__ a0, const float* __restrict__ a2, const float* __restrict__ g2, const float* __restrict__ k_k, const float* __restrict__ k_a,
                                             const float* __restrict__ r_k, float* __restrict__ RW) {
    LAS float* xm = (LAS float*)c.lds; LAS float* tw = xm + RWC; LAS float* ad = tw + 64; LAS float* sg = ad + 64;
    const int tid = c.tid;
    float* R = RW; float* WD = RW + (size_t)MPAD * BW; float* K2 = WD + (size_t)MPAD * BW; float* V = K2 + (size_t)MPAD * BW; float* KK = V + (size_t)MPAD * BW;
    float* BV = KK + (size_t)MPAD * BW; float* G = BV + (size_t)MPAD * BW; float* BON = G + (size_t)MPAD * BW;
    for (int row = c.bid; row < MT; row += c.G) {
        const bf16_t* ur = U + (size_t)row * NINP + U_RU; const bf16_t* pr = ur - NINP; const float* ps = nullptr; bool first;
        if (row < MP) first = (row % PS) == 0; else { first = ((row - MP) % SS) == 0; ps = shift + (size_t)((row - MP) / SS) * RWC; }
        for (int cc = tid; cc < RWC; cc += 512) { const float x = bf2f(ur[cc]); const float s = first ? (ps ? ps[cc] : 0.f) : bf2f(pr[cc]); xm[cc] = x + (s - x) * mu[cc]; }
        __syncthreads();
        if (tid < 64) { tw[tid] = tanhf(xm[3072 + tid]); ad[tid] = xm[3136 + tid]; }
        if (tid >= 128 && tid < 256) sg[tid - 128] = sigmoidf_(xm[3200 + tid - 128]);
        __syncthreads();
        for (int qd = 0; qd < 2; ++qd) {
            const int cc = qd * 512 + tid; float accw = w0[cc], acca = a0[cc], accg = 0.f;
#pragma unroll 4
            for (int j = 0; j < 64; ++j) { accw += tw[j] * w2[j * BW + cc]; acca += ad[j] * a2[j * BW + cc]; }
#pragma unroll 4
            for (int j = 0; j < 128; ++j) accg += sg[j] * g2[j * BW + cc];
            const float lw = -softplusf_(-accw) - 0.5f, decay = __expf(-__expf(lw)), a = sigmoidf_(acca);
            const float r = xm[cc], k = xm[1024 + cc], v = xm[2048 + cc];
            const float kkr = k * k_k[cc]; const float ss = wave_sum(kkr * kkr); const float kk = kkr / fmaxf(sqrtf(ss), 1e-12f);
            const float k2 = k * (1.0f + (a - 1.0f) * k_a[cc]); const float rk = wave_sum(r * k2 * r_k[cc]);
            const size_t o = (size_t)row * BW + cc;
            R[o] = r; WD[o] = decay; K2[o] = k2; V[o] = v; KK[o] = kk; BV[o] = kk * a; G[o] = accg; BON[o] = rk * v;
        }
        __syncthreads();
    }
}
__device__ __forceinline__ int kperm_pos(int k) { return (k & ~31) + 8 * ((k >> 2) & 3) + 4 * ((k >> 4) & 1) + (k & 3); }
__device__ __forceinline__ void ph_swa_prompt(const Ctx& c, const bf16_t* __restrict__ U, const float* __restrict__ sinks, bf16_t* __restrict__ OB) {
    LAS bf16_t* K_l = (LAS bf16_t*)c.lds;
    LAS bf16_t* VT_l = K_l + 192 * 72;
    const int tid = c.tid, lane = c.lane, r = lane & 15, q = lane >> 4, w = c.wave;
    for (int u = c.bid; u < PB * 64 * 2; u += c.G) {
        const int b = u >> 7, qb = (u >> 1) & 63, kvh = u & 1, h = kvh * 8 + w;
        const int tok0 = qb * 64 - 128;
        const size_t seq0 = (size_t)b * PS;
        for (int idx = tid; idx < 192 * 8; idx += 512) { const int kl = idx >> 3, c8 = idx & 7, tk = tok0 + kl; u32x4 kv = (u32x4){0u, 0u, 0u, 0u}, vv = kv;
            if (tk >= 0) { const bf16_t* ur = U + (seq0 + tk) * NINP; kv = *(const u32x4*)(ur + U_SK + kvh * 64 + c8 * 8); vv = *(const u32x4*)(ur + U_SV + kvh * 64 + c8 * 8); }
            *(LAS u32x4*)(K_l + kl * 72 + c8 * 8) = kv;
            const int kp = kperm_pos(kl); LAS bf16_t* vp = VT_l + (c8 * 8) * 200 + kp;
            vp[0] = (bf16_t)(vv.x & 0xffffu); vp[200] = (bf16_t)(vv.x >> 16); vp[400] = (bf16_t)(vv.y & 0xffffu); vp[600] = (bf16_t)(vv.y >> 16);
            vp[800] = (bf16_t)(vv.z & 0xffffu); vp[1000] = (bf16_t)(vv.z >> 16); vp[1200] = (bf16_t)(vv.w & 0xffffu); vp[1400] = (bf16_t)(vv.w >> 16); }
        __syncthreads();
        const float slope = exp2f(-0.5f * (float)(h + 1)), sink = sinks[h];
#pragma unroll 1
        for (int i = 0; i < 4; ++i) {
            const size_t qrow = seq0 + qb * 64 + i * 16 + r;
            const bf16x8 qf0 = *(const bf16x8*)(U + qrow * NINP + U_SQ + h * 64 + q * 8), qf1 = *(const bf16x8*)(U + qrow * NINP + U_SQ + h * 64 + 32 + q * 8);
            const int kt0 = i & ~1;
            f32x4 s[10]; float mx = sink;
#pragma unroll
            for (int kt = 0; kt < 10; ++kt) { const LAS bf16_t* kp = K_l + ((kt0 + kt) * 16 + r) * 72 + q * 8;
                f32x4 d = mma16(*(const LAS bf16x8*)kp, qf0, (f32x4){0.f, 0.f, 0.f, 0.f}); d = mma16(*(const LAS bf16x8*)(kp + 32), qf1, d);
#pragma unroll
                for (int jj = 0; jj < 4; ++jj) { const int kl = (kt0 + kt) * 16 + q * 4 + jj, dist = i * 16 + r + 128 - kl;
                    const float v = (dist >= 0 && dist <= 128 && tok0 + kl >= 0) ? d[jj] * 0.125f - slope * (float)dist : -1e30f; d[jj] = v; mx = fmaxf(mx, v); }
                s[kt] = d; }
            mx = fmaxf(mx, __shfl_xor(mx, 16, 64)); mx = fmaxf(mx, __shfl_xor(mx, 32, 64));
            float sum = 0.f; bf16x8 pf[5];
#pragma unroll
            for (int kp = 0; kp < 5; ++kp) { f32x4 a = s[2 * kp], bq = s[2 * kp + 1];
#pragma unroll
                for (int jj = 0; jj < 4; ++jj) { a[jj] = __expf(a[jj] - mx); bq[jj] = __expf(bq[jj] - mx); sum += a[jj] + bq[jj]; }
                pf[kp] = pack_acc(a, bq); }
            sum += __shfl_xor(sum, 16, 64); sum += __shfl_xor(sum, 32, 64);
            const float inv = 1.0f / (sum + __expf(sink - mx));
            bf16_t* op = OB + qrow * BW + h * 64 + q * 4;
#pragma unroll
            for (int dt = 0; dt < 4; ++dt) { f32x4 o = (f32x4){0.f, 0.f, 0.f, 0.f};
#pragma unroll
                for (int kp = 0; kp < 5; ++kp) o = mma16(*(const LAS bf16x8*)(VT_l + (dt * 16 + r) * 200 + (kt0 + 2 * kp) * 16 + q * 8), pf[kp], o);
                u32x2 ov; ov.x = pk2(o[0] * inv, o[1] * inv); ov.y = pk2(o[2] * inv, o[3] * inv); *(u32x2*)(op + dt * 16) = ov; }
        }
        __syncthreads();
    }
}

__device__ __forceinline__ void ph_swa_sample(const Ctx& c, const bf16_t* __restrict__ U, const float* __restrict__ ck, const float* __restrict__ cv, const float* __restrict__ sinks, bf16_t* __restrict__ OB) {
    LAS bf16_t* K_l = (LAS bf16_t*)c.lds;
    LAS bf16_t* VT_l = K_l + 160 * 72;
    const int tid = c.tid, lane = c.lane, r = lane & 15, q = lane >> 4, w = c.wave;
    for (int u = c.bid; u < SB * 2; u += c.G) {
        const int sq = u >> 1, kvh = u & 1;
        for (int idx = tid; idx < 160 * 8; idx += 512) { const int kl = idx >> 3, c8 = idx & 7; float kx[8], vx[8];
#pragma unroll
            for (int e = 0; e < 8; ++e) { kx[e] = 0.f; vx[e] = 0.f; }
            if (kl < 128) { const size_t o = ((size_t)sq * 128 + kl) * 128 + kvh * 64 + c8 * 8; const f32x4 a = *(const f32x4*)(ck + o), b2 = *(const f32x4*)(ck + o + 4), c2 = *(const f32x4*)(cv + o), d2 = *(const f32x4*)(cv + o + 4);
                kx[0] = a[0]; kx[1] = a[1]; kx[2] = a[2]; kx[3] = a[3]; kx[4] = b2[0]; kx[5] = b2[1]; kx[6] = b2[2]; kx[7] = b2[3];
                vx[0] = c2[0]; vx[1] = c2[1]; vx[2] = c2[2]; vx[3] = c2[3]; vx[4] = d2[0]; vx[5] = d2[1]; vx[6] = d2[2]; vx[7] = d2[3]; }
            else if (kl < 132) { const bf16_t* ur = U + (size_t)(MP + sq * SS + kl - 128) * NINP; unpack8(*(const u32x4*)(ur + U_SK + kvh * 64 + c8 * 8), kx); unpack8(*(const u32x4*)(ur + U_SV + kvh * 64 + c8 * 8), vx); }
            *(LAS u32x4*)(K_l + kl * 72 + c8 * 8) = (u32x4){pk2(kx[0], kx[1]), pk2(kx[2], kx[3]), pk2(kx[4], kx[5]), pk2(kx[6], kx[7])};
            LAS bf16_t* vp = VT_l + (c8 * 8) * 168 + kperm_pos(kl);
#pragma unroll
            for (int e = 0; e < 8; ++e) vp[e * 168] = f2bf(vx[e]); }
        __syncthreads();
        if (w < 2) {
            const int h = kvh * 8 + w * 4 + (r >> 2), tk = r & 3; const size_t qrow = (size_t)(MP + sq * SS + tk);
            const float slope = exp2f(-0.5f * (float)(h + 1)), sink = sinks[h];
            const bf16x8 qf0 = *(const bf16x8*)(U + qrow * NINP + U_SQ + h * 64 + q * 8), qf1 = *(const bf16x8*)(U + qrow * NINP + U_SQ + h * 64 + 32 + q * 8);
            f32x4 s[10]; float mx = sink;
#pragma unroll
            for (int kt = 0; kt < 10; ++kt) { const LAS bf16_t* kp = K_l + (kt * 16 + r) * 72 + q * 8;
                f32x4 d = mma16(*(const LAS bf16x8*)kp, qf0, (f32x4){0.f, 0.f, 0.f, 0.f}); d = mma16(*(const LAS bf16x8*)(kp + 32), qf1, d);
#pragma unroll
                for (int jj = 0; jj < 4; ++jj) { const int kl = kt * 16 + q * 4 + jj, dist = 128 + tk - kl;
                    const float v = (dist >= 0 && dist <= 128) ? d[jj] * 0.125f - slope * (float)dist : -1e30f; d[jj] = v; mx = fmaxf(mx, v); }
                s[kt] = d; }
            mx = fmaxf(mx, __shfl_xor(mx, 16, 64)); mx = fmaxf(mx, __shfl_xor(mx, 32, 64));
            float sum = 0.f; bf16x8 pf[5];
#pragma unroll
            for (int kp = 0; kp < 5; ++kp) { f32x4 a = s[2 * kp], bq = s[2 * kp + 1];
#pragma unroll
                for (int jj = 0; jj < 4; ++jj) { a[jj] = __expf(a[jj] - mx); bq[jj] = __expf(bq[jj] - mx); sum += a[jj] + bq[jj]; }
                pf[kp] = pack_acc(a, bq); }
            sum += __shfl_xor(sum, 16, 64); sum += __shfl_xor(sum, 32, 64);
            const float inv = 1.0f / (sum + __expf(sink - mx));
            bf16_t* op = OB + qrow * BW + h * 64 + q * 4;
#pragma unroll
            for (int dt = 0; dt < 4; ++dt) { f32x4 o = (f32x4){0.f, 0.f, 0.f, 0.f};
#pragma unroll
                for (int kp = 0; kp < 5; ++kp) o = mma16(*(const LAS bf16x8*)(VT_l + (dt * 16 + r) * 168 + kp * 32 + q * 8), pf[kp], o);
                u32x2 ov; ov.x = pk2(o[0] * inv, o[1] * inv); ov.y = pk2(o[2] * inv, o[3] * inv); *(u32x2*)(op + dt * 16) = ov; }
        }
        __syncthreads();
    }
}

__device__ __forceinline__ void ph_lrw(const Ctx& c, const float* __restrict__ w2, const float* __restrict__ a2, const float* __restrict__ g2, bf16_t* __restrict__ LRW) {
    for (int idx = c.bid * 512 + c.tid; idx < NL * 256 * 1024; idx += c.G * 512) {
        const int ch = idx & 1023, j = (idx >> 10) & 255, l = idx >> 18;
        const float v = j < 64 ? w2[((size_t)l * 64 + j) * BW + ch] : (j < 128 ? a2[((size_t)l * 64 + j - 64) * BW + ch] : g2[((size_t)l * 128 + j - 128) * BW + ch]);
        LRW[((size_t)l * 1024 + ch) * 256 + j] = f2bf(v);
    }
}
constexpr int RWP_UNITS = (MP / 64) * 4 + SB * 4;
__device__ __forceinline__ void rwp_unit_info(int u, int& row0, int& ntok, int& hg, int& sq, bool& seq_first) {
    if (u < (MP / 64) * 4) { const int blk = u >> 2; hg = u & 3; row0 = blk * 64; ntok = 64; sq = -1; seq_first = (row0 % PS) == 0; }
    else { const int s = u - (MP / 64) * 4; sq = s >> 2; hg = s & 3; row0 = MP + sq * SS; ntok = SS; seq_first = true; }
}
__device__ __forceinline__ void ph_rwkv_pre(const Ctx& c, const bf16_t* __restrict__ U, const float* __restrict__ shift, const float* __restrict__ mu, const float* __restrict__ w0, const float* __restrict__ w2,
                                            const float* __restrict__ a0, const float* __restrict__ a2, const float* __restrict__ g2, const float* __restrict__ k_k, const float* __restrict__ k_a,
                                            const float* __restrict__ r_k, float* __restrict__ RW, bf16_t* __restrict__ RB, const bf16_t* __restrict__ LRW) {
    LAS bf16_t* P_l = (LAS bf16_t*)c.lds; LAS bf16_t* Kn_l = P_l + 4608; LAS bf16_t* Bn_l = Kn_l + 4608; LAS bf16_t* Q_l = Bn_l + 4608;
    LAS bf16_t* PT_l = Q_l + 4608; LAS bf16_t* BhT_l = PT_l + 4608; LAS bf16_t* KhT_l = BhT_l + 4608; LAS bf16_t* VT_l = KhT_l + 4608;
    LAS float* A_l = (LAS float*)(c.lds + 73728);
    LAS bf16_t* BmT_l = (LAS bf16_t*)(c.lds + 78848); LAS bf16_t* F_l = (LAS bf16_t*)(c.lds + 81920); LAS bf16_t* Tinv_l = (LAS bf16_t*)(c.lds + 84992);
    LAS bf16_t* PpT_l = (LAS bf16_t*)(c.lds + 88064);
    LAS bf16_t* BmpT_l = (LAS bf16_t*)(c.lds + 97280);
    LAS float* GC_l = (LAS float*)(c.lds + 100352);
    LAS float* lg_l = (LAS float*)(c.lds + 125952);
    LAS bf16_t* act_l = (LAS bf16_t*)c.lds;
    LAS bf16_t* wT_l = act_l + 64 * 264;
    LAS bf16_t* aT_l = wT_l + 64 * 72;
    LAS bf16_t* gT_l = aT_l + 64 * 72;
    LAS float* pre_l = (LAS float*)(c.lds + 73728);
    const int tid = c.tid, lane = c.lane, r = lane & 15, q = lane >> 4, w = c.wave;
    float* Gg = RW + 6 * (size_t)MPAD * BW; float* BON = RW + 7 * (size_t)MPAD * BW;
    for (int u = c.bid; u < RWP_UNITS; u += c.G) {
        int row0, ntok, hg, sq; bool seq_first; rwp_unit_info(u, row0, ntok, hg, sq, seq_first);
        const float* sh = sq >= 0 ? shift + (size_t)sq * RWC : nullptr;
        const int nstage = ntok == 64 ? 64 : 16;
        for (int idx = tid; idx < nstage * 32; idx += 512) {
            const int t = idx >> 5, c8 = idx & 31, cc = 3072 + c8 * 8; float val[8];
#pragma unroll
            for (int e2 = 0; e2 < 8; ++e2) val[e2] = 0.f;
            if (t < ntok) { const bf16_t* ur = U + (size_t)(row0 + t) * NINP + U_RU; float x[8], p[8];
                unpack8(*(const u32x4*)(ur + cc), x);
                if (!(t == 0 && seq_first)) unpack8(*(const u32x4*)(ur + cc - NINP), p);
                else if (sh) { const f32x4 s0v = *(const f32x4*)(sh + cc), s1v = *(const f32x4*)(sh + cc + 4); p[0] = s0v[0]; p[1] = s0v[1]; p[2] = s0v[2]; p[3] = s0v[3]; p[4] = s1v[0]; p[5] = s1v[1]; p[6] = s1v[2]; p[7] = s1v[3]; }
                else {
#pragma unroll
                    for (int e2 = 0; e2 < 8; ++e2) p[e2] = 0.f; }
                const f32x4 m0 = *(const f32x4*)(mu + cc), m1 = *(const f32x4*)(mu + cc + 4);
#pragma unroll
                for (int e2 = 0; e2 < 8; ++e2) { const float xm = x[e2] + (p[e2] - x[e2]) * (e2 < 4 ? m0[e2] : m1[e2 - 4]); val[e2] = c8 < 8 ? tanh_fast(xm) : (c8 < 16 ? xm : sigmoidf_(xm)); } }
            *(LAS u32x4*)(act_l + t * 264 + c8 * 8) = (u32x4){pk2(val[0], val[1]), pk2(val[2], val[3]), pk2(val[4], val[5]), pk2(val[6], val[7])};
        }
        __syncthreads();
        bf16x8 af[8];
        { const int tb = w & 3;
#pragma unroll
          for (int ks = 0; ks < 8; ++ks) af[ks] = *(const LAS bf16x8*)(act_l + (tb * 16 + r) * 264 + ks * 32 + q * 8); }
        __syncthreads();
#pragma unroll 1
        for (int hh = 0; hh < 4; ++hh) { const int h = hg * 4 + hh;
        { const int tb = w & 3, chf = w >> 2;
          if (tb * 16 < nstage) {
#pragma unroll
            for (int e2 = 0; e2 < 2; ++e2) { const int cb = chf * 2 + e2; f32x4 dw = (f32x4){0.f, 0.f, 0.f, 0.f}, da = dw, dg = dw;
                const bf16_t* wr = LRW + ((size_t)h * 64 + cb * 16 + r) * 256 + q * 8;
#pragma unroll
                for (int ks = 0; ks < 2; ++ks) { dw = mma16(*(const bf16x8*)(wr + ks * 32), af[ks], dw); da = mma16(*(const bf16x8*)(wr + 64 + ks * 32), af[2 + ks], da); }
#pragma unroll
                for (int ks = 0; ks < 4; ++ks) dg = mma16(*(const bf16x8*)(wr + 128 + ks * 32), af[4 + ks], dg);
                const int o = (tb * 16 + r) * 68 + cb * 16 + q * 4;
                *(LAS f32x4*)(pre_l + o) = dw; *(LAS f32x4*)(pre_l + 64 * 68 + o) = da; *(LAS f32x4*)(pre_l + 2 * 64 * 68 + o) = dg; } } }
        __syncthreads();
        const int t = tid >> 3, cg = tid & 7, c0 = h * 64 + cg * 8, sc = t >> 4;
        float rr[8], k2[8], kap[8], bet[8], nlw[8];
        { float vx[8], gg[8], kkr[8]; float ss = 0.f, rk = 0.f;
          if (t < ntok) {
            const size_t row = (size_t)(row0 + t); const bf16_t* ur = U + row * NINP + U_RU; const bool fst = (t == 0 && seq_first);
            float kx[8];
#pragma unroll
            for (int part = 0; part < 3; ++part) { const int cc = part * 1024 + c0; float x[8], p[8];
                unpack8(*(const u32x4*)(ur + cc), x);
                if (!fst) unpack8(*(const u32x4*)(ur + cc - NINP), p);
                else {
#pragma unroll
                    for (int j = 0; j < 8; ++j) p[j] = sh ? sh[cc + j] : 0.f; }
                const f32x4 mA = *(const f32x4*)(mu + cc), mB = *(const f32x4*)(mu + cc + 4);
#pragma unroll
                for (int j = 0; j < 8; ++j) { const float xm = x[j] + (p[j] - x[j]) * (j < 4 ? mA[j] : mB[j - 4]); if (part == 0) rr[j] = xm; else if (part == 1) kx[j] = xm; else vx[j] = xm; } }
            float pw[8], pa[8], pkk[8], pka[8], prk[8];
#pragma unroll
            for (int hf = 0; hf < 2; ++hf) { const f32x4 v0 = *(const f32x4*)(w0 + c0 + hf * 4), v1 = *(const f32x4*)(a0 + c0 + hf * 4), v2 = *(const f32x4*)(k_k + c0 + hf * 4), v3 = *(const f32x4*)(k_a + c0 + hf * 4), v4 = *(const f32x4*)(r_k + c0 + hf * 4);
#pragma unroll
                for (int j = 0; j < 4; ++j) { pw[hf * 4 + j] = v0[j]; pa[hf * 4 + j] = v1[j]; pkk[hf * 4 + j] = v2[j]; pka[hf * 4 + j] = v3[j]; prk[hf * 4 + j] = v4[j]; } }
            float lwp[8], app[8];
#pragma unroll
            for (int hf = 0; hf < 2; ++hf) { const f32x4 v0 = *(const LAS f32x4*)(pre_l + t * 68 + cg * 8 + hf * 4), v1 = *(const LAS f32x4*)(pre_l + 64 * 68 + t * 68 + cg * 8 + hf * 4), v2 = *(const LAS f32x4*)(pre_l + 2 * 64 * 68 + t * 68 + cg * 8 + hf * 4);
#pragma unroll
                for (int j = 0; j < 4; ++j) { lwp[hf * 4 + j] = v0[j]; app[hf * 4 + j] = v1[j]; gg[hf * 4 + j] = v2[j]; } }
#pragma unroll
            for (int j = 0; j < 8; ++j) {
                const float lw = -softplus_fast(-(pw[j] + lwp[j])) - 0.5f; nlw[j] = -__expf(lw); const float av = sigmoidf_(pa[j] + app[j]);
                kkr[j] = kx[j] * pkk[j]; ss += kkr[j] * kkr[j]; k2[j] = kx[j] * (1.0f + (av - 1.0f) * pka[j]); rk += rr[j] * k2[j] * prk[j]; bet[j] = av; }
          } else {
#pragma unroll
            for (int j = 0; j < 8; ++j) { rr[j] = 0.f; k2[j] = 0.f; kkr[j] = 0.f; bet[j] = 0.f; nlw[j] = 0.f; vx[j] = 0.f; gg[j] = 0.f; }
          }
          ss += __shfl_xor(ss, 1, 64); ss += __shfl_xor(ss, 2, 64); ss += __shfl_xor(ss, 4, 64);
          rk += __shfl_xor(rk, 1, 64); rk += __shfl_xor(rk, 2, 64); rk += __shfl_xor(rk, 4, 64);
          const float inv = 1.0f / fmaxf(sqrtf(ss), 1e-12f);
#pragma unroll
          for (int j = 0; j < 8; ++j) { kap[j] = kkr[j] * inv; bet[j] = kap[j] * bet[j]; }
          if (t < ntok) { const size_t o = (size_t)(row0 + t) * BW + c0;
              *(f32x4*)(Gg + o) = (f32x4){gg[0], gg[1], gg[2], gg[3]}; *(f32x4*)(Gg + o + 4) = (f32x4){gg[4], gg[5], gg[6], gg[7]};
              *(f32x4*)(BON + o) = (f32x4){rk * vx[0], rk * vx[1], rk * vx[2], rk * vx[3]}; *(f32x4*)(BON + o + 4) = (f32x4){rk * vx[4], rk * vx[5], rk * vx[6], rk * vx[7]}; }
          *(LAS f32x4*)(lg_l + t * 68 + cg * 8) = (f32x4){nlw[0], nlw[1], nlw[2], nlw[3]}; *(LAS f32x4*)(lg_l + t * 68 + cg * 8 + 4) = (f32x4){nlw[4], nlw[5], nlw[6], nlw[7]};
#pragma unroll
          for (int j = 0; j < 8; ++j) VT_l[(cg * 8 + j) * 72 + t] = f2bf(vx[j]);
        }
        __syncthreads();
        if (tid < 256) { const int cc = tid & 63, s4 = tid >> 6; float run = 0.f;
#pragma unroll
            for (int i = 0; i < 16; ++i) { const int o = (s4 * 16 + i) * 68 + cc; run += lg_l[o]; lg_l[o] = run; } }
        __syncthreads();
        { unsigned pp[4], pq[4], pk[4], pb[4];
#pragma unroll
          for (int j = 0; j < 8; j += 2) { float vP[2], vQ[2], vK[2], vB[2];
#pragma unroll
              for (int e = 0; e < 2; ++e) { const int jj = j + e, cc = cg * 8 + jj; const float ci = lg_l[t * 68 + cc], cC = lg_l[(sc * 16 + 15) * 68 + cc];
                  const float ei = __expf(-ci), eh = __expf(cC - ci);
                  vP[e] = kap[jj] * __expf(ci - nlw[jj]); vQ[e] = rr[jj] * __expf(ci); vK[e] = k2[jj] * ei; vB[e] = bet[jj] * ei;
                  PT_l[cc * 72 + t] = f2bf(vP[e]); BhT_l[cc * 72 + t] = f2bf(bet[jj] * eh); KhT_l[cc * 72 + t] = f2bf(k2[jj] * eh); }
              pp[j >> 1] = pk2(vP[0], vP[1]); pq[j >> 1] = pk2(vQ[0], vQ[1]); pk[j >> 1] = pk2(vK[0], vK[1]); pb[j >> 1] = pk2(vB[0], vB[1]); }
          const int o = t * 72 + cg * 8;
          *(LAS u32x4*)(P_l + o) = (u32x4){pp[0], pp[1], pp[2], pp[3]}; *(LAS u32x4*)(Q_l + o) = (u32x4){pq[0], pq[1], pq[2], pq[3]};
          *(LAS u32x4*)(Kn_l + o) = (u32x4){pk[0], pk[1], pk[2], pk[3]}; *(LAS u32x4*)(Bn_l + o) = (u32x4){pb[0], pb[1], pb[2], pb[3]};
          if ((t & 15) == 15) {
#pragma unroll
              for (int j = 0; j < 8; ++j) GC_l[sc * 64 + cg * 8 + j] = __expf(lg_l[t * 68 + cg * 8 + j]); } }
        __syncthreads();
        const int nsub = ntok == 64 ? 4 : 1;
        const bf16x8 zfrag = (bf16x8){0, 0, 0, 0, 0, 0, 0, 0};
        for (int id = w; id < nsub * 3; id += 8) { const int s4 = id / 3, prod = id - s4 * 3; f32x4 d = (f32x4){0.f, 0.f, 0.f, 0.f};
            const LAS bf16_t* X = (prod == 1 ? P_l : Bn_l) + (s4 * 16 + r) * 72 + q * 8; const LAS bf16_t* Y = (prod == 0 ? P_l : (prod == 1 ? Kn_l : Q_l)) + (s4 * 16 + r) * 72 + q * 8;
#pragma unroll
            for (int ks = 0; ks < 2; ++ks) d = mma16(*(const LAS bf16x8*)(X + ks * 32), *(const LAS bf16x8*)(Y + ks * 32), d);
            if (prod == 0) { f32x4 o4;
#pragma unroll
                for (int jj = 0; jj < 4; ++jj) o4[jj] = (q * 4 + jj < r) ? d[jj] : 0.f;
                *(LAS f32x4*)(A_l + s4 * 320 + r * 20 + q * 4) = o4; }
            else { float o4[4];
#pragma unroll
                for (int jj = 0; jj < 4; ++jj) o4[jj] = (prod == 1 ? (r < q * 4 + jj) : (q * 4 + jj <= r)) ? d[jj] : 0.f;
                u32x2 o; o.x = pk2(o4[0], o4[1]); o.y = pk2(o4[2], o4[3]); *(LAS u32x2*)((prod == 1 ? BmT_l : F_l) + s4 * 384 + r * 24 + q * 4) = o; } }
        __syncthreads();
        if (w == 0 && (lane >> 4) < nsub) { const int s4 = lane >> 4, jc = lane & 15; float x[16];
#pragma unroll
            for (int tt = 0; tt < 16; ++tt) { float s = (tt == jc) ? 1.f : 0.f;
#pragma unroll
                for (int i = 0; i < tt; ++i) s -= A_l[s4 * 320 + tt * 20 + i] * x[i];
                x[tt] = s; }
#pragma unroll
            for (int tt = 0; tt < 16; ++tt) Tinv_l[s4 * 384 + tt * 24 + jc] = f2bf(x[tt]); }
        __syncthreads();
        for (int id = w; id < nsub * 5; id += 8) { const int s4 = id / 5, rem = id - s4 * 5;
            const bf16x8 xf = q < 2 ? *(const LAS bf16x8*)(Tinv_l + s4 * 384 + r * 24 + q * 8) : zfrag;
            const bf16x8 yf = q < 2 ? (rem < 4 ? *(const LAS bf16x8*)(PT_l + (rem * 16 + r) * 72 + s4 * 16 + q * 8) : *(const LAS bf16x8*)(BmT_l + s4 * 384 + r * 24 + q * 8)) : zfrag;
            const f32x4 d = mma16(xf, yf, (f32x4){0.f, 0.f, 0.f, 0.f});
            u32x2 o; o.x = pk2(d[0], d[1]); o.y = pk2(d[2], d[3]);
            if (rem < 4) *(LAS u32x2*)(PpT_l + (rem * 16 + r) * 72 + s4 * 16 + q * 4) = o; else *(LAS u32x2*)(BmpT_l + s4 * 384 + r * 24 + q * 4) = o; }
        __syncthreads();
        { const int chunk0 = sq >= 0 ? PB * 16 * 256 + sq * 16 + h : ((row0 / PS) * 16 + h) * 256 + ((row0 % PS) >> 4);
          for (int id = w; id < nsub * 25; id += 8) { const int s4 = id / 25, rem = id - s4 * 25; bf16_t* blob = RB + (size_t)(chunk0 + s4) * RB_EL;
            const bf16x8 fF = q < 2 ? *(const LAS bf16x8*)(F_l + s4 * 384 + r * 24 + q * 8) : zfrag;
            if (rem < 4) {
                const bf16x8 xf = q < 2 ? *(const LAS bf16x8*)(PpT_l + (rem * 16 + r) * 72 + s4 * 16 + q * 8) : zfrag;
                const f32x4 d = mma16(xf, fF, (f32x4){0.f, 0.f, 0.f, 0.f});
                const u32x2 qv = *(const LAS u32x2*)(Q_l + (s4 * 16 + r) * 72 + rem * 16 + q * 4);
                u32x2 o; o.x = pk2(__uint_as_float(qv.x << 16) - d[0], __uint_as_float(qv.x & 0xffff0000u) - d[1]); o.y = pk2(__uint_as_float(qv.y << 16) - d[2], __uint_as_float(qv.y & 0xffff0000u) - d[3]);
                *(u32x2*)(blob + RB_QP + r * 72 + 32 * (rem >> 1) + 8 * q + 4 * (rem & 1)) = o;
            } else if (rem == 4) {
                f32x4 d2 = (f32x4){0.f, 0.f, 0.f, 0.f};
#pragma unroll
                for (int ks = 0; ks < 2; ++ks) d2 = mma16(*(const LAS bf16x8*)(Kn_l + (s4 * 16 + r) * 72 + ks * 32 + q * 8), *(const LAS bf16x8*)(Q_l + (s4 * 16 + r) * 72 + ks * 32 + q * 8), d2);
                const bf16x8 xf = q < 2 ? *(const LAS bf16x8*)(BmpT_l + s4 * 384 + r * 24 + q * 8) : zfrag;
                const f32x4 d1 = mma16(xf, fF, (f32x4){0.f, 0.f, 0.f, 0.f});
                float o4[4];
#pragma unroll
                for (int jj = 0; jj < 4; ++jj) o4[jj] = ((q * 4 + jj <= r) ? d2[jj] : 0.f) - d1[jj];
                u32x2 o; o.x = pk2(o4[0], o4[1]); o.y = pk2(o4[2], o4[3]); *(u32x2*)(blob + RB_EP + r * 24 + q * 4) = o;
            } else if (rem < 21) {
                const int cib = (rem - 5) >> 2, cob = (rem - 5) & 3;
                const bf16x8 xf = q < 2 ? *(const LAS bf16x8*)(PpT_l + (cib * 16 + r) * 72 + s4 * 16 + q * 8) : zfrag;
                const bf16x8 yf = q < 2 ? *(const LAS bf16x8*)(BhT_l + (cob * 16 + r) * 72 + s4 * 16 + q * 8) : zfrag;
                const f32x4 d = mma16(xf, yf, (f32x4){0.f, 0.f, 0.f, 0.f});
                const float gc = GC_l[s4 * 64 + cob * 16 + r]; float o4[4];
#pragma unroll
                for (int jj = 0; jj < 4; ++jj) o4[jj] = ((cib == cob && q * 4 + jj == r) ? gc : 0.f) - d[jj];
                u32x2 o; o.x = pk2(o4[0], o4[1]); o.y = pk2(o4[2], o4[3]); *(u32x2*)(blob + (cob * 16 + r) * 72 + 32 * (cib >> 1) + 8 * q + 4 * (cib & 1)) = o;
            } else {
                const int cb = rem - 21;
                const bf16x8 xf = q < 2 ? *(const LAS bf16x8*)(BmpT_l + s4 * 384 + r * 24 + q * 8) : zfrag;
                const bf16x8 yf = q < 2 ? *(const LAS bf16x8*)(BhT_l + (cb * 16 + r) * 72 + s4 * 16 + q * 8) : zfrag;
                const f32x4 d = mma16(xf, yf, (f32x4){0.f, 0.f, 0.f, 0.f});
                const u32x2 kv = *(const LAS u32x2*)(KhT_l + (cb * 16 + r) * 72 + s4 * 16 + q * 4);
                u32x2 o; o.x = pk2(__uint_as_float(kv.x << 16) - d[0], __uint_as_float(kv.x & 0xffff0000u) - d[1]); o.y = pk2(__uint_as_float(kv.y << 16) - d[2], __uint_as_float(kv.y & 0xffff0000u) - d[3]);
                *(u32x2*)(blob + RB_KHP + (cb * 16 + r) * 24 + q * 4) = o;
            } }
          for (int idx = tid; idx < nsub * 128; idx += 512) { const int s4 = idx >> 7, cc = (idx >> 1) & 63, hf = idx & 1;
              *(u32x4*)(RB + (size_t)(chunk0 + s4) * RB_EL + RB_VT + cc * 24 + hf * 8) = *(const LAS u32x4*)(VT_l + cc * 72 + s4 * 16 + hf * 8); } }
        __syncthreads();
        }
    }
}

__device__ __forceinline__ void ph_rwkv_scan_naive(const Ctx& c, const float* __restrict__ RW, const float* __restrict__ s0, const float* __restrict__ lng, const float* __restrict__ lnb, bf16_t* __restrict__ OB,
                                                   float* __restrict__ outP, float* __restrict__ outS) {
    const float* R = RW; const float* WD = RW + (size_t)MPAD * BW; const float* K2 = WD + (size_t)MPAD * BW; const float* V = K2 + (size_t)MPAD * BW; const float* KK = V + (size_t)MPAD * BW;
    const float* BV = KK + (size_t)MPAD * BW; const float* G = BV + (size_t)MPAD * BW; const float* BON = G + (size_t)MPAD * BW;
    const int lane = c.lane;
    for (int it = 0;; ++it) {
        const int u = (it * 8 + c.wave) * c.G + c.bid;
        if (u >= (PB + SB) * 16) break;
        const int sq = u >> 4, h = u & 15;
        int row0, L; seq_info(sq, row0, L);
        float S[64];
        if (sq >= PB) { const float* p = s0 + (((size_t)(sq - PB) * 16 + h) * 64 + lane) * 64;
#pragma unroll
            for (int j = 0; j < 64; ++j) S[j] = p[j]; }
        else {
#pragma unroll
            for (int j = 0; j < 64; ++j) S[j] = 0.f; }
        const float lg = lng[h * 64 + lane], lb = lnb[h * 64 + lane];
        for (int t = 0; t < L; ++t) {
            const size_t base = (size_t)(row0 + t) * BW + h * 64; const float v = V[base + lane];
            float d = 0.f;
#pragma unroll
            for (int j = 0; j < 64; ++j) d += S[j] * KK[base + j];
            float y = 0.f;
#pragma unroll
            for (int j = 0; j < 64; ++j) { S[j] = S[j] * WD[base + j] - d * BV[base + j] + v * K2[base + j]; y += S[j] * R[base + j]; }
            const float mean = wave_sum(y) * (1.0f / 64.0f), dy = y - mean, var = wave_sum(dy * dy) * (1.0f / 64.0f);
            const float yn = dy * rsqrtf(var + 64e-5f) * lg + lb;
            OB[base + lane] = f2bf((yn + BON[base + lane]) * G[base + lane]);
        }
        float* op = (sq < PB ? outP + (((size_t)sq * 16 + h) * 64 + lane) * 64 : outS + (((size_t)(sq - PB) * 16 + h) * 64 + lane) * 64);
#pragma unroll
        for (int j = 0; j < 64; ++j) op[j] = S[j];
    }
}
__device__ __forceinline__ void ph_rwkv_scan2(const Ctx& c, int boff, const float* __restrict__ RW, const float* __restrict__ s0, const float* __restrict__ lng, const float* __restrict__ lnb, bf16_t* __restrict__ OB,
                                              float* __restrict__ outP, float* __restrict__ outS) {
    LAS float* opb = (LAS float*)c.lds;
    LAS float* yb = opb + 2 * 16 * 384;
    const int tid = c.tid, lane = c.lane, w = c.wave, rl = lane >> 3, cg = lane & 7, vrow = w * 8 + rl;
    const float* G = RW + 6 * (size_t)MPAD * BW; const float* BON = RW + 7 * (size_t)MPAD * BW;
    for (int u = (c.bid - boff + c.G) % c.G; u < (PB + SB) * 16; u += c.G) {
        const int sq = u >> 4, h = u & 15;
        int row0, L; seq_info(sq, row0, L);
        float S[8];
        if (sq >= PB) { const float* p = s0 + (((size_t)(sq - PB) * 16 + h) * 64 + vrow) * 64 + cg * 8;
#pragma unroll
            for (int j = 0; j < 8; ++j) S[j] = p[j]; }
        else {
#pragma unroll
            for (int j = 0; j < 8; ++j) S[j] = 0.f; }
        const float lg = lng[h * 64 + lane], lb = lnb[h * 64 + lane];
        const int nb = (L + 15) >> 4;
#define RW_STAGE(bi_) do { const int t0_ = (bi_) * 16, nT_ = (L - t0_) < 16 ? (L - t0_) : 16; LAS float* dst_ = opb + ((bi_) & 1) * 16 * 384; \
        for (int idx = tid; idx < nT_ * 96; idx += 512) { const int t = idx / 96, rem = idx - t * 96, slot = rem >> 4, c4 = rem & 15; \
            const int arr = slot == 0 ? 1 : slot == 1 ? 4 : slot == 2 ? 5 : slot == 3 ? 2 : slot == 4 ? 0 : 3; \
            *(LAS f32x4*)(dst_ + t * 384 + slot * 64 + c4 * 4) = *(const f32x4*)(RW + (size_t)arr * MPAD * BW + (size_t)(row0 + t0_ + t) * BW + h * 64 + c4 * 4); } } while (0)
        RW_STAGE(0);
        for (int bi = 0; bi < nb; ++bi) {
            __syncthreads();
            if (bi + 1 < nb) RW_STAGE(bi + 1);
            const int t0 = bi * 16, nT = (L - t0) < 16 ? (L - t0) : 16; const LAS float* src = opb + (bi & 1) * 16 * 384;
            for (int tt = 0; tt < nT; ++tt) {
                const LAS float* b = src + tt * 384 + cg * 8;
                const f32x4 w0 = *(const LAS f32x4*)(b), w1 = *(const LAS f32x4*)(b + 4), k0 = *(const LAS f32x4*)(b + 64), k1 = *(const LAS f32x4*)(b + 68);
                const f32x4 b0 = *(const LAS f32x4*)(b + 128), b1 = *(const LAS f32x4*)(b + 132), q0 = *(const LAS f32x4*)(b + 192), q1 = *(const LAS f32x4*)(b + 196);
                const f32x4 r0 = *(const LAS f32x4*)(b + 256), r1 = *(const LAS f32x4*)(b + 260); const float v = src[tt * 384 + 320 + vrow];
                float d = (S[0] * k0[0] + S[1] * k0[1]) + (S[2] * k0[2] + S[3] * k0[3]) + (S[4] * k1[0] + S[5] * k1[1]) + (S[6] * k1[2] + S[7] * k1[3]);
                d += __shfl_xor(d, 1, 64); d += __shfl_xor(d, 2, 64); d += __shfl_xor(d, 4, 64);
                float y = 0.f;
#pragma unroll
                for (int j = 0; j < 4; ++j) { S[j] = S[j] * w0[j] - d * b0[j] + v * q0[j]; y += S[j] * r0[j]; S[4 + j] = S[4 + j] * w1[j] - d * b1[j] + v * q1[j]; y += S[4 + j] * r1[j]; }
                y += __shfl_xor(y, 1, 64); y += __shfl_xor(y, 2, 64); y += __shfl_xor(y, 4, 64);
                if (cg == 0) yb[tt * 64 + vrow] = y;
            }
            __syncthreads();
            for (int tt = w; tt < nT; tt += 8) {
                const float y = yb[tt * 64 + lane]; const float mean = wave_sum(y) * (1.0f / 64.0f), dy = y - mean, var = wave_sum(dy * dy) * (1.0f / 64.0f);
                const float yn = dy * rsqrtf(var + 64e-5f) * lg + lb; const size_t o = (size_t)(row0 + t0 + tt) * BW + h * 64 + lane;
                OB[o] = f2bf((yn + BON[o]) * G[o]);
            }
        }
#undef RW_STAGE
        float* op = (sq < PB ? outP + (((size_t)sq * 16 + h) * 64 + vrow) * 64 : outS + (((size_t)(sq - PB) * 16 + h) * 64 + vrow) * 64) + cg * 8;
#pragma unroll
        for (int j = 0; j < 8; ++j) op[j] = S[j];
        __syncthreads();
    }
}
constexpr int RS_SLOTS = 8, RS_SLOT_B = RB_EL * 2;
__device__ __forceinline__ void ph_rwkv_seq(const Ctx& c, int boff, const bf16_t* __restrict__ RB, const float* __restrict__ s0, float* __restrict__ outP, float* __restrict__ outS, bf16_t* __restrict__ OB) {
    const int lane = c.lane, r = lane & 15, q = lane >> 4, w = c.wave;
    LAS unsigned char* ring = c.lds;
    for (int u = (c.bid - boff + c.G) % c.G; u < (PB + SB) * 16; u += c.G) {
        const int sq = u >> 4, h = u & 15;
        int nch, ch0, row0, ntok; const float* sp = nullptr; float* op;
        if (sq < PB) { nch = 256; ch0 = (sq * 16 + h) * 256; row0 = sq * PS; ntok = 16; op = outP + (size_t)(sq * 16 + h) * 4096; }
        else { nch = 1; ch0 = PB * 16 * 256 + (sq - PB) * 16 + h; row0 = MP + (sq - PB) * SS; ntok = SS; sp = s0 + (size_t)((sq - PB) * 16 + h) * 4096; op = outS + (size_t)((sq - PB) * 16 + h) * 4096; }
        if (w >= 4) {
            const int lw = w - 4, p0 = lw < 2 ? lw * 5 : 10 + (lw - 2) * 4, np = lw < 2 ? 5 : 4;
#define RS_ISSUE(ci_) do { const int cc_ = (ci_) < nch ? (ci_) : nch - 1; const char* g_ = (const char*)(RB + (size_t)(ch0 + cc_) * RB_EL) + p0 * 1024 + lane * 16; \
            LAS unsigned char* d_ = ring + ((ci_) % RS_SLOTS) * RS_SLOT_B + p0 * 1024; \
            _Pragma("unroll") for (int p_ = 0; p_ < 5; ++p_) if (p_ < np) __builtin_amdgcn_global_load_lds((const unsigned*)(g_ + p_ * 1024), (LAS unsigned*)(d_ + p_ * 1024), 16, 0, 0); } while (0)
            for (int ci = 0; ci < RS_SLOTS - 1; ++ci) RS_ISSUE(ci);
            if (lw < 2) asm volatile("s_waitcnt vmcnt(30)" ::: "memory"); else asm volatile("s_waitcnt vmcnt(24)" ::: "memory");
            __builtin_amdgcn_s_barrier();
            for (int ci = 0; ci < nch; ++ci) {
                RS_ISSUE(ci + RS_SLOTS - 1);
                if (lw < 2) asm volatile("s_waitcnt vmcnt(30)" ::: "memory"); else asm volatile("s_waitcnt vmcnt(24)" ::: "memory");
                __builtin_amdgcn_s_barrier();
            }
#undef RS_ISSUE
            asm volatile("s_waitcnt vmcnt(0)" ::: "memory");
        } else {
            const int vb = w; f32x4 acc[4];
#pragma unroll
            for (int kb = 0; kb < 4; ++kb) acc[kb] = sp ? *(const f32x4*)(sp + (size_t)(vb * 16 + r) * 64 + kb * 16 + q * 4) : (f32x4){0.f, 0.f, 0.f, 0.f};
            const bf16x8 zfrag = (bf16x8){0, 0, 0, 0, 0, 0, 0, 0};
            __builtin_amdgcn_s_barrier();
            for (int ci = 0; ci < nch; ++ci) {
                const LAS bf16_t* blob = (const LAS bf16_t*)(ring + (ci % RS_SLOTS) * RS_SLOT_B);
                const bf16x8 t0 = pack_acc(acc[0], acc[1]), t1 = pack_acc(acc[2], acc[3]);
                const bf16x8 vt = q < 2 ? *(const LAS bf16x8*)(blob + RB_VT + (vb * 16 + r) * 24 + q * 8) : zfrag;
                const bf16x8 ep = q < 2 ? *(const LAS bf16x8*)(blob + RB_EP + r * 24 + q * 8) : zfrag;
                f32x4 y = mma16(t0, *(const LAS bf16x8*)(blob + RB_QP + r * 72 + q * 8), (f32x4){0.f, 0.f, 0.f, 0.f});
                y = mma16(t1, *(const LAS bf16x8*)(blob + RB_QP + r * 72 + 32 + q * 8), y);
                y = mma16(vt, ep, y);
#pragma unroll
                for (int kb = 0; kb < 4; ++kb) { f32x4 a = mma16(*(const LAS bf16x8*)(blob + (kb * 16 + r) * 72 + q * 8), t0, (f32x4){0.f, 0.f, 0.f, 0.f});
                    a = mma16(*(const LAS bf16x8*)(blob + (kb * 16 + r) * 72 + 32 + q * 8), t1, a);
                    const bf16x8 kh = q < 2 ? *(const LAS bf16x8*)(blob + RB_KHP + (kb * 16 + r) * 24 + q * 8) : zfrag;
                    acc[kb] = mma16(kh, vt, a); }
                if (r < ntok) { u32x2 o; o.x = pk2(y[0], y[1]); o.y = pk2(y[2], y[3]); *(u32x2*)(OB + (size_t)(row0 + ci * 16 + r) * BW + h * 64 + vb * 16 + q * 4) = o; }
                asm volatile("s_waitcnt lgkmcnt(0)" ::: "memory");
                __builtin_amdgcn_s_barrier();
            }
#pragma unroll
            for (int kb = 0; kb < 4; ++kb) *(f32x4*)(op + (size_t)(vb * 16 + r) * 64 + kb * 16 + q * 4) = acc[kb];
        }
        __syncthreads();
    }
}
__device__ __forceinline__ void ph_rwkv_fin(const Ctx& c, const float* __restrict__ RW, const float* __restrict__ lng, const float* __restrict__ lnb, const bf16_t* __restrict__ RAW, bf16_t* __restrict__ OB) {
    const int lane = c.lane; const float* G = RW + 6 * (size_t)MPAD * BW; const float* BON = RW + 7 * (size_t)MPAD * BW;
    for (int i = c.bid * 8 + c.wave; i < MT * 4; i += c.G * 8) {
        const int row = i >> 2, cc = (i & 3) * 256 + lane * 4; const size_t o = (size_t)row * BW + cc; bf16_t* p = OB + o;
        const u32x2 raw = *(const u32x2*)(RAW + o); float x[4] = {__uint_as_float(raw.x << 16), __uint_as_float(raw.x & 0xffff0000u), __uint_as_float(raw.y << 16), __uint_as_float(raw.y & 0xffff0000u)};
        float s = (x[0] + x[1]) + (x[2] + x[3]); s += __shfl_xor(s, 1, 64); s += __shfl_xor(s, 2, 64); s += __shfl_xor(s, 4, 64); s += __shfl_xor(s, 8, 64);
        const float mean = s * (1.0f / 64.0f); float qq = 0.f;
#pragma unroll
        for (int j = 0; j < 4; ++j) { const float d = x[j] - mean; qq += d * d; }
        qq += __shfl_xor(qq, 1, 64); qq += __shfl_xor(qq, 2, 64); qq += __shfl_xor(qq, 4, 64); qq += __shfl_xor(qq, 8, 64);
        const float rstd = rsqrtf(qq * (1.0f / 64.0f) + 64e-5f);
        const f32x4 gg = *(const f32x4*)(lng + cc), bb = *(const f32x4*)(lnb + cc), bo = *(const f32x4*)(BON + o), gt = *(const f32x4*)(G + o); float ov[4];
#pragma unroll
        for (int j = 0; j < 4; ++j) ov[j] = ((x[j] - mean) * rstd * gg[j] + bb[j] + bo[j]) * gt[j];
        u32x2 oo; oo.x = pk2(ov[0], ov[1]); oo.y = pk2(ov[2], ov[3]); *(u32x2*)p = oo;
    }
}

__device__ __forceinline__ void ph_memattn_sample(const Ctx& c, const bf16_t* __restrict__ U, const float* __restrict__ mk, const float* __restrict__ mv, bf16_t* __restrict__ OB) {
    LAS float* qs = (LAS float*)c.lds; LAS float* ps = qs + 2 * 4 * 256;
    const int hh = c.tid >> 8, vt = c.tid & 255, lane = c.lane;
    for (int u = c.bid; u < SB * 2; u += c.G) {
        const int sq = u >> 1, h = (u & 1) * 2 + hh;
#pragma unroll
        for (int t = 0; t < 4; ++t) qs[(hh * 4 + t) * 256 + vt] = bf2f(U[(size_t)(MP + sq * SS + t) * NINP + U_MQ + h * 256 + vt]) * 0.0625f;
        __syncthreads();
        { const float* kr = mk + (((size_t)sq * MEMT + vt) * 4 + h) * 256; float s[4] = {0.f, 0.f, 0.f, 0.f};
            for (int d = 0; d < 256; d += 4) { const f32x4 kv = *(const f32x4*)(kr + d);
#pragma unroll
                for (int t = 0; t < 4; ++t) { const LAS float* qq = qs + (hh * 4 + t) * 256 + d; s[t] += kv[0] * qq[0] + kv[1] * qq[1] + kv[2] * qq[2] + kv[3] * qq[3]; } }
#pragma unroll
            for (int t = 0; t < 4; ++t) ps[(hh * 4 + t) * 256 + vt] = s[t]; }
        __syncthreads();
        { LAS float* pr = ps + c.wave * 256; float x[4]; float mx = -3.0e38f;
#pragma unroll
            for (int j = 0; j < 4; ++j) { x[j] = pr[lane + 64 * j]; mx = fmaxf(mx, x[j]); }
            mx = wave_max(mx); float s = 0.f;
#pragma unroll
            for (int j = 0; j < 4; ++j) { x[j] = __expf(x[j] - mx); s += x[j]; }
            const float inv = 1.0f / wave_sum(s);
#pragma unroll
            for (int j = 0; j < 4; ++j) pr[lane + 64 * j] = x[j] * inv; }
        __syncthreads();
        { float o[4] = {0.f, 0.f, 0.f, 0.f}; const float* vr = mv + ((size_t)sq * MEMT * 4 + h) * 256 + vt;
            for (int m = 0; m < MEMT; ++m) { const float vv = vr[(size_t)m * 1024];
#pragma unroll
                for (int t = 0; t < 4; ++t) o[t] += ps[(hh * 4 + t) * 256 + m] * vv; }
#pragma unroll
            for (int t = 0; t < 4; ++t) OB[(size_t)(MP + sq * SS + t) * BW + h * 256 + vt] = f2bf(o[t]); }
        __syncthreads();
    }
}

template <int K, int LDA, int LDB> __device__ __forceinline__ void skinny_pair(const Ctx& c, const bf16_t* __restrict__ A, const bf16_t* __restrict__ B0, const bf16_t* __restrict__ B1, f32x4 (&out)[2], int rot) {
    LAS f32x4* red = (LAS f32x4*)c.lds;
    const int lane = c.lane, r = lane & 15, q = lane >> 4, w = c.wave;
    constexpr int KS = K / 8;
    const bf16_t* ap = A + (size_t)r * LDA + w * KS + q * 8; const bf16_t* b0 = B0 + (size_t)r * LDB + w * KS + q * 8; const bf16_t* b1 = B1 + (size_t)r * LDB + w * KS + q * 8;
    f32x4 acc[2][8];
#pragma unroll
    for (int n = 0; n < 2; ++n)
#pragma unroll
        for (int m = 0; m < 8; ++m) acc[n][m] = (f32x4){0.f, 0.f, 0.f, 0.f};
    int kk = (int)((unsigned)rot % (unsigned)(KS / 32));
#pragma unroll 2
    for (int it = 0; it < KS / 32; ++it) { const int ks = kk; kk = kk + 1 == KS / 32 ? 0 : kk + 1;
        const bf16x8 f0 = *(const bf16x8*)(b0 + ks * 32), f1 = *(const bf16x8*)(b1 + ks * 32); bf16x8 af[8];
#pragma unroll
        for (int m = 0; m < 8; ++m) af[m] = *(const bf16x8*)(ap + (size_t)(m * 16) * LDA + ks * 32);
#pragma unroll
        for (int m = 0; m < 8; ++m) { acc[0][m] = mma16(f0, af[m], acc[0][m]); acc[1][m] = mma16(f1, af[m], acc[1][m]); } }
    __syncthreads();
#pragma unroll
    for (int n = 0; n < 2; ++n)
#pragma unroll
        for (int m = 0; m < 8; ++m) red[(w * 16 + n * 8 + m) * 64 + lane] = acc[n][m];
    __syncthreads();
#pragma unroll
    for (int n = 0; n < 2; ++n) { f32x4 s = red[(n * 8 + w) * 64 + lane];
#pragma unroll
        for (int ww = 1; ww < 8; ++ww) s += red[(ww * 16 + n * 8 + w) * 64 + lane];
        out[n] = s; }
}
template <int K, int LDA, int LDB> __device__ __forceinline__ f32x4 skinny_one(const Ctx& c, const bf16_t* __restrict__ A, const bf16_t* __restrict__ B0, int rot) {
    LAS f32x4* red = (LAS f32x4*)c.lds;
    const int lane = c.lane, r = lane & 15, q = lane >> 4, w = c.wave;
    constexpr int KS = K / 8, NK = KS / 32;
    const bf16_t* ap = A + (size_t)r * LDA + w * KS + q * 8; const bf16_t* b0 = B0 + (size_t)r * LDB + w * KS + q * 8;
    f32x4 acc[8];
#pragma unroll
    for (int m = 0; m < 8; ++m) acc[m] = (f32x4){0.f, 0.f, 0.f, 0.f};
    int kk = (int)((unsigned)rot % (unsigned)NK);
#pragma unroll 4
    for (int it = 0; it < NK; ++it) { const int ks = kk; kk = kk + 1 == NK ? 0 : kk + 1;
        const bf16x8 f0 = *(const bf16x8*)(b0 + ks * 32); bf16x8 af[8];
#pragma unroll
        for (int m = 0; m < 8; ++m) af[m] = *(const bf16x8*)(ap + (size_t)(m * 16) * LDA + ks * 32);
#pragma unroll
        for (int m = 0; m < 8; ++m) acc[m] = mma16(f0, af[m], acc[m]); }
    __syncthreads();
#pragma unroll
    for (int m = 0; m < 8; ++m) red[(w * 8 + m) * 64 + lane] = acc[m];
    __syncthreads();
    f32x4 s = red[w * 64 + lane];
#pragma unroll
    for (int ww = 1; ww < 8; ++ww) s += red[(ww * 8 + w) * 64 + lane];
    return s;
}
__device__ __forceinline__ u32x2 pk4(const f32x4 v) { u32x2 o; o.x = pk2(v[0], v[1]); o.y = pk2(v[2], v[3]); return o; }
#define SKINNY_LOOP(total_) for (int s = c.bid - base; s >= 0 && s < (total_); s += ncu)
__device__ __forceinline__ void ph_sk_in(const Ctx& c, int base, int ncu, const bf16_t* __restrict__ HB, const bf16_t* __restrict__ W, bf16_t* __restrict__ U) {
    const int r = c.lane & 15, q = c.lane >> 4, w = c.wave;
    SKINNY_LOOP(NINP / 32) { f32x4 o[2]; skinny_pair<DM, DM, DM>(c, HB + (size_t)MP * DM, W + (size_t)(s * 32) * DM, W + (size_t)(s * 32 + 16) * DM, o, s);
        bf16_t* up = U + (size_t)(MP + w * 16 + r) * NINP + s * 32 + q * 4; *(u32x2*)up = pk4(o[0]); *(u32x2*)(up + 16) = pk4(o[1]); }
}
__device__ __forceinline__ void ph_sk_merge(const Ctx& c, int base, int ncu, const bf16_t* __restrict__ BR, const bf16_t* __restrict__ W, const bf16_t* __restrict__ U, const float* __restrict__ gate_b, bf16_t* __restrict__ MGB) {
    const int r = c.lane & 15, q = c.lane >> 4, w = c.wave;
    SKINNY_LOOP(DM / 16) { const size_t row = (size_t)(MP + w * 16 + r); const int col = s * 16 + q * 4; f32x4 tot = (f32x4){0.f, 0.f, 0.f, 0.f};
#pragma unroll 1
        for (int z = 0; z < 4; ++z) { const f32x4 o = skinny_one<BW, BW, BW>(c, BR + ((size_t)z * MPAD + MP) * BW, W + ((size_t)z * DM + s * 16) * BW, s + z);
            const u32x2 gp = *(const u32x2*)(U + row * NINP + U_GP + z * DM + col); const f32x4 gb = *(const f32x4*)(gate_b + z * DM + col);
            tot[0] += sigmoidf_(__uint_as_float(gp.x << 16) + gb[0]) * o[0]; tot[1] += sigmoidf_(__uint_as_float(gp.x & 0xffff0000u) + gb[1]) * o[1];
            tot[2] += sigmoidf_(__uint_as_float(gp.y << 16) + gb[2]) * o[2]; tot[3] += sigmoidf_(__uint_as_float(gp.y & 0xffff0000u) + gb[3]) * o[3]; }
        *(u32x2*)(MGB + row * DM + col) = pk4(tot); }
}
template <int K> __device__ __forceinline__ void ph_sk_res(const Ctx& c, int base, int ncu, const bf16_t* __restrict__ A, const bf16_t* __restrict__ W, const float* __restrict__ R, float* __restrict__ Y) {
    const int r = c.lane & 15, q = c.lane >> 4, w = c.wave;
    SKINNY_LOOP(DM / 16) { const f32x4 o = skinny_one<K, K, K>(c, A + (size_t)MP * K, W + (size_t)(s * 16) * K, s);
        const size_t off = (size_t)(MP + w * 16 + r) * DM + s * 16 + q * 4; *(f32x4*)(Y + off) = *(const f32x4*)(R + off) * ALPHA + o; }
}
__device__ __forceinline__ void ph_sk_gu(const Ctx& c, int base, int ncu, const bf16_t* __restrict__ X1B, const bf16_t* __restrict__ W, bf16_t* __restrict__ ACT) {
    const int r = c.lane & 15, q = c.lane >> 4, w = c.wave;
    SKINNY_LOOP(DFF / 16) { const int t = s >> 3, j0 = (s & 7) * 16; f32x4 o[2];
        skinny_pair<DM, DM, DM>(c, X1B + (size_t)MP * DM, W + (size_t)(t * 256 + j0) * DM, W + (size_t)(t * 256 + 128 + j0) * DM, o, s);
        f32x4 v;
#pragma unroll
        for (int j = 0; j < 4; ++j) v[j] = o[0][j] * sigmoidf_(o[0][j]) * o[1][j];
        *(u32x2*)(ACT + (size_t)(MP + w * 16 + r) * DFF + t * 128 + j0 + q * 4) = pk4(v); }
}
#undef SKINNY_LOOP

constexpr int LDS_BAR_OFF = 147456;
constexpr int LDS_BYTES = LDS_BAR_OFF + 64;
struct Args { const float* in[37]; float* out; unsigned char* ws; };

typedef pg8::Gemm<DM, DM, DM, 2, 8, NL, 1, false, 0, 0, (long)DM * DM, 0> GemmMem;
typedef pg8::Gemm<DM, DM, DM, MP / 256, NINP / 256> GemmIn;
typedef pg8::Gemm<NINP, 1024, 256, PS / 256, 1, 8, 4, false, (long)PS * NINP, 256, 256 * 1024, 256> GemmScore;
typedef pg8::Gemm<256, 256, 256, PS / 256, 1, 8, 4, false, (long)4 * 4096 * 256, (long)4096 * 256, 4 * 65536, 65536> GemmPV;
typedef pg8::Gemm<BW, BW, BW, MP / 256, DM / 256, 4, 1, true, (long)MPAD * BW, 0, (long)DM * BW, 0> GemmBranch;
typedef pg8::Gemm<DM, DM, DM, MP / 256, DM / 256> GemmOut;
typedef pg8::Gemm<DM, DM, DM, MP / 256, 2 * DFF / 256> GemmGU;
typedef pg8::Gemm<DFF, DFF, DFF, MP / 256, DM / 256> GemmDown;
template <class GT> __device__ __forceinline__ GT mk_gemm(const Ctx& c, const bf16_t* A, const bf16_t* B) { GT g; g.A = A; g.B = B; g.G = c.G; g.c = c.bid; return g; }

template <int OFF> __device__ __forceinline__ unsigned long long karg_u64(unsigned long long kargs) {
    unsigned long long p; asm volatile("s_load_dwordx2 %0, %1, %2\n\ts_waitcnt lgkmcnt(0)" : "=s"(p) : "s"(kargs), "n"(OFF) : "memory"); return p;
}
#define INP(k) ((const float*)karg_u64<(k) * 8>(kargs))
#define OUTP() ((float*)karg_u64<37 * 8>(kargs))
#define WSP() ((unsigned char*)karg_u64<38 * 8>(kargs))

__global__ void __launch_bounds__(512, 2) mega_fwd(Args a_unused) {
    extern __shared__ __attribute__((aligned(16))) unsigned char lds_raw[];
    const unsigned long long kargs = (unsigned long long)__builtin_amdgcn_kernarg_segment_ptr();
    Ctx c0; c0.tid = threadIdx.x; c0.lane = c0.tid & 63; c0.wave = __builtin_amdgcn_readfirstlane(c0.tid >> 6); c0.bid = blockIdx.x; c0.G = gridDim.x; c0.lds = (LAS unsigned char*)lds_raw;
    if (c0.tid < 4) ((LAS unsigned*)(c0.lds + LDS_BAR_OFF))[c0.tid] = 0u;
    __syncthreads();
    const XcdBarrier bar = xcd_barrier_post((unsigned*)(WSP() + WS_CTL), (volatile LAS unsigned*)(c0.lds + LDS_BAR_OFF));

#define WPREP_LAYER(cc_, L_) do { unsigned char* ws_ = WSP(); \
      ph_wprep(cc_, INP(10) + (size_t)(L_) * DM * NIN, (bf16_t*)(ws_ + WS_WIN) + (size_t)(L_) * NINP * DM, DM, NIN, NINP, 1, 1, 0, 0); \
      ph_wprep(cc_, INP(29) + (size_t)(L_) * 4 * BW * DM, (bf16_t*)(ws_ + WS_WBR) + (size_t)(L_) * 4 * DM * BW, BW, DM, DM, 0, 4, (size_t)BW * DM, (size_t)DM * BW); \
      ph_wprep(cc_, INP(30) + (size_t)(L_) * DM * DM, (bf16_t*)(ws_ + WS_WOUT) + (size_t)(L_) * DM * DM, DM, DM, DM, 0, 1, 0, 0); \
      ph_wprep(cc_, INP(33) + (size_t)(L_) * DM * 2 * DFF, (bf16_t*)(ws_ + WS_WGU) + (size_t)(L_) * 2 * DFF * DM, DM, 2 * DFF, 2 * DFF, 2, 1, 0, 0); \
      ph_wprep(cc_, INP(34) + (size_t)(L_) * DFF * DM, (bf16_t*)(ws_ + WS_WDN) + (size_t)(L_) * DM * DFF, DFF, DM, DM, 0, 1, 0, 0); } while (0)
    { const Ctx c = fresh(c0); unsigned char* ws = WSP();
      ph_wprep(c, INP(28), (bf16_t*)(ws + WS_WMEM), DM, DM, DM, 0, NL, (size_t)DM * DM, (size_t)DM * DM);
      WPREP_LAYER(c, 0);
      ph_lrw(c, INP(19), INP(21), INP(22), (bf16_t*)(ws + WS_LRW));
      ph_xprep(c, INP(0), INP(1), INP(2), (float*)(ws + WS_HF), (bf16_t*)(ws + WS_HB), (bf16_t*)(ws + WS_MEMB)); }
    xcd_barrier(bar);
    { const Ctx c = fresh(c0); unsigned char* ws = WSP(); float* out = OUTP();
      GemmMem g = mk_gemm<GemmMem>(c, (const bf16_t*)(ws + WS_MEMB), (const bf16_t*)(ws + WS_WMEM));
      pg8::EpiMem E; E.outK = out + O_MKP; E.outV = out + O_MVP; E.kb = (bf16_t*)(ws + WS_MKB); E.vt = (bf16_t*)(ws + WS_MVT); pg8::gemm_phase<GemmMem, pg8::EpiMem, true, true>(c.lds, c.tid, g, E); }

    for (int l = 0; l < NL; ++l) {
        { const Ctx c = fresh(c0); unsigned char* ws = WSP();
          GemmIn g = mk_gemm<GemmIn>(c, (const bf16_t*)(ws + WS_HB), (const bf16_t*)(ws + WS_WIN) + (size_t)l * NINP * DM);
          pg8::EpiBf16 E; E.O = (bf16_t*)(ws + WS_U); E.zs = 0; E.ldc = NINP; E.pad = 0; pg8::gemm_phase<GemmIn, pg8::EpiBf16, true, true>(c.lds, c.tid, g, E); }
        { const Ctx c = fresh(c0); unsigned char* ws = WSP(); ph_sk_in(c, c.G > 192 ? 96 : 0, c.G > 192 ? c.G - 96 : c.G, (const bf16_t*)(ws + WS_HB), (const bf16_t*)(ws + WS_WIN) + (size_t)l * NINP * DM, (bf16_t*)(ws + WS_U)); }
        xcd_barrier(bar);
        { const Ctx c = fresh(c0); unsigned char* ws = WSP(); float* out = OUTP(); const bf16_t* U = (const bf16_t*)(ws + WS_U); bf16_t* BR = (bf16_t*)(ws + WS_BR);
          (void)out; (void)BR;
          ph_gla_pre(c, U, INP(12) + (size_t)l * 16 * 512, INP(13) + (size_t)l * 512, (bf16_t*)(ws + WS_GLQD), (bf16_t*)(ws + WS_GLKH), (bf16_t*)(ws + WS_GLE), (bf16_t*)(ws + WS_GLVT), (float*)(ws + WS_GLGC)); }
        { const Ctx c = fresh(c0); unsigned char* ws = WSP();
          ph_rwkv_pre(c, (const bf16_t*)(ws + WS_U), INP(9) + (size_t)l * SB * RWC, INP(17) + (size_t)l * RWC, INP(18) + (size_t)l * BW, INP(19) + (size_t)l * 64 * BW, INP(20) + (size_t)l * BW, INP(21) + (size_t)l * 64 * BW,
                       INP(22) + (size_t)l * 128 * BW, INP(23) + (size_t)l * BW, INP(24) + (size_t)l * BW, INP(25) + (size_t)l * BW, (float*)(ws + WS_RW), (bf16_t*)(ws + WS_RB), (const bf16_t*)(ws + WS_LRW) + (size_t)l * 1024 * 256); }
        { const Ctx c = fresh(c0); unsigned char* ws = WSP();
          GemmScore g = mk_gemm<GemmScore>(c, (const bf16_t*)(ws + WS_U) + U_MQ, (const bf16_t*)(ws + WS_MKB) + (size_t)l * 512 * 1024);
          pg8::EpiScore E; E.SC = (float*)(ws + WS_SC); pg8::gemm_phase<GemmScore, pg8::EpiScore, true, true>(c.lds, c.tid, g, E); }
        xcd_barrier(bar);
        { const Ctx c = fresh(c0); unsigned char* ws = WSP(); float* out = OUTP();
          ph_rwkv_seq(c, 64, (const bf16_t*)(ws + WS_RB), INP(8) + (size_t)l * SB * 16 * 4096, out + O_RWP + (size_t)l * PB * 16 * 4096, out + O_RWS + (size_t)l * SB * 16 * 4096,
                      (bf16_t*)(ws + WS_RAW) + (size_t)MPAD * BW); }
        { const Ctx c = fresh(c0); unsigned char* ws = WSP(); float* out = OUTP();
          ph_gla_seq(c, 32, (const bf16_t*)(ws + WS_GLQD), (const bf16_t*)(ws + WS_GLKH), (const bf16_t*)(ws + WS_GLE), (const bf16_t*)(ws + WS_GLVT), (const float*)(ws + WS_GLGC),
                     INP(7) + (size_t)l * SB * 4 * 32768, out + O_GLAP + (size_t)l * PB * 4 * 32768, out + O_GLAS + (size_t)l * SB * 4 * 32768, (bf16_t*)(ws + WS_RAW)); }
        { const Ctx c = fresh(c0); unsigned char* ws = WSP(); ph_softmax256(c, (const float*)(ws + WS_SC), (bf16_t*)(ws + WS_PB), 8 * 4096); }
        if ((c0.bid < 32 || c0.bid >= 96) && c0.G > 96) {
        { Ctx c = fresh(c0); c.bid = c.bid < 32 ? c.bid : c.bid - 64; c.G = c.G - 64; unsigned char* ws = WSP(); ph_swa_prompt(c, (const bf16_t*)(ws + WS_U), INP(16) + (size_t)l * 16, (bf16_t*)(ws + WS_BR) + (size_t)MPAD * BW); }
        { Ctx c = fresh(c0); c.bid = c.bid < 32 ? c.bid : c.bid - 64; c.G = c.G - 64; unsigned char* ws = WSP();
          ph_swa_sample(c, (const bf16_t*)(ws + WS_U), INP(3) + (size_t)l * SB * 16384, INP(4) + (size_t)l * SB * 16384, INP(16) + (size_t)l * 16, (bf16_t*)(ws + WS_BR) + (size_t)MPAD * BW); }
        { Ctx c = fresh(c0); c.bid = c.bid < 32 ? c.bid : c.bid - 64; c.G = c.G - 64; unsigned char* ws = WSP();
          ph_memattn_sample(c, (const bf16_t*)(ws + WS_U), INP(5) + (size_t)l * SB * MEMT * 1024, INP(6) + (size_t)l * SB * MEMT * 1024, (bf16_t*)(ws + WS_BR) + (size_t)3 * MPAD * BW); }
        { Ctx c = fresh(c0); c.bid = c.bid < 32 ? c.bid : c.bid - 64; c.G = c.G - 64; unsigned char* ws = WSP();
          ph_copy_outs(c, (const bf16_t*)(ws + WS_U), INP(3) + (size_t)l * SB * 16384, INP(4) + (size_t)l * SB * 16384, OUTP(), l); }
          if (l + 1 < NL) { Ctx c = fresh(c0); c.bid = c.bid < 32 ? c.bid : c.bid - 64; c.G = c.G - 64; WPREP_LAYER(c, l + 1); }
        }
        xcd_barrier(bar);
        { const Ctx c = fresh(c0); unsigned char* ws = WSP(); ph_rwkv_fin(c, (const float*)(ws + WS_RW), INP(26) + (size_t)l * BW, INP(27) + (size_t)l * BW, (const bf16_t*)(ws + WS_RAW) + (size_t)MPAD * BW, (bf16_t*)(ws + WS_BR) + (size_t)2 * MPAD * BW); }
        { const Ctx c = fresh(c0); unsigned char* ws = WSP(); ph_gla_fin(c, (const bf16_t*)(ws + WS_U), INP(14) + (size_t)l * BW, INP(15) + (size_t)l * BW, (const bf16_t*)(ws + WS_RAW), (bf16_t*)(ws + WS_BR)); }
        { const Ctx c = fresh(c0); unsigned char* ws = WSP();
          GemmPV g = mk_gemm<GemmPV>(c, (const bf16_t*)(ws + WS_PB), (const bf16_t*)(ws + WS_MVT) + (size_t)l * 8 * 65536);
          pg8::EpiPV E; E.O = (bf16_t*)(ws + WS_BR) + (size_t)3 * MPAD * BW; pg8::gemm_phase<GemmPV, pg8::EpiPV, true, true>(c.lds, c.tid, g, E); }
        xcd_barrier(bar);
        { const Ctx c = fresh(c0); unsigned char* ws = WSP();
          GemmBranch g = mk_gemm<GemmBranch>(c, (const bf16_t*)(ws + WS_BR), (const bf16_t*)(ws + WS_WBR) + (size_t)l * 4 * DM * BW);
          pg8::EpiMerge E; E.MG = (float*)(ws + WS_MG); E.MGB = (bf16_t*)(ws + WS_MGB); E.U = (const bf16_t*)(ws + WS_U); E.gate_b = INP(11) + (size_t)l * 4 * DM; pg8::gemm_phase<GemmBranch, pg8::EpiMerge, true, true>(c.lds, c.tid, g, E); }
        { const Ctx c = fresh(c0); unsigned char* ws = WSP(); ph_sk_merge(c, 0, c.G, (const bf16_t*)(ws + WS_BR), (const bf16_t*)(ws + WS_WBR) + (size_t)l * 4 * DM * BW, (const bf16_t*)(ws + WS_U), INP(11) + (size_t)l * 4 * DM, (bf16_t*)(ws + WS_MGB)); }
        xcd_barrier(bar);
        { const Ctx c = fresh(c0); unsigned char* ws = WSP();
          GemmOut g = mk_gemm<GemmOut>(c, (const bf16_t*)(ws + WS_MGB), (const bf16_t*)(ws + WS_WOUT) + (size_t)l * DM * DM);
          pg8::EpiRes E; E.R = (const float*)(ws + WS_HF); E.Y = (float*)(ws + WS_Y); pg8::gemm_phase<GemmOut, pg8::EpiRes, true, true>(c.lds, c.tid, g, E); }
        { const Ctx c = fresh(c0); unsigned char* ws = WSP(); ph_sk_res<DM>(c, c.G > 192 ? 128 : 0, c.G > 192 ? c.G - 128 : c.G, (const bf16_t*)(ws + WS_MGB), (const bf16_t*)(ws + WS_WOUT) + (size_t)l * DM * DM, (const float*)(ws + WS_HF), (float*)(ws + WS_Y)); }
        xcd_barrier(bar);
        { const Ctx c = fresh(c0); unsigned char* ws = WSP(); ph_ln(c, (const float*)(ws + WS_Y), INP(31) + (size_t)l * DM, INP(32) + (size_t)l * DM, (float*)(ws + WS_X1F), (bf16_t*)(ws + WS_X1B), nullptr, MT, 0); }
        xcd_barrier(bar);
        { const Ctx c = fresh(c0); unsigned char* ws = WSP();
          GemmGU g = mk_gemm<GemmGU>(c, (const bf16_t*)(ws + WS_X1B), (const bf16_t*)(ws + WS_WGU) + (size_t)l * 2 * DFF * DM);
          pg8::EpiSwiGLU E; E.O = (bf16_t*)(ws + WS_ACT); pg8::gemm_phase<GemmGU, pg8::EpiSwiGLU, true, true>(c.lds, c.tid, g, E); }
        { const Ctx c = fresh(c0); unsigned char* ws = WSP(); ph_sk_gu(c, c.G > 192 ? 128 : 0, c.G > 192 ? c.G - 128 : c.G, (const bf16_t*)(ws + WS_X1B), (const bf16_t*)(ws + WS_WGU) + (size_t)l * 2 * DFF * DM, (bf16_t*)(ws + WS_ACT)); }
        xcd_barrier(bar);
        { const Ctx c = fresh(c0); unsigned char* ws = WSP();
          GemmDown g = mk_gemm<GemmDown>(c, (const bf16_t*)(ws + WS_ACT), (const bf16_t*)(ws + WS_WDN) + (size_t)l * DM * DFF);
          pg8::EpiRes E; E.R = (const float*)(ws + WS_X1F); E.Y = (float*)(ws + WS_Y); pg8::gemm_phase<GemmDown, pg8::EpiRes, true, true>(c.lds, c.tid, g, E); }
        { const Ctx c = fresh(c0); unsigned char* ws = WSP(); ph_sk_res<DFF>(c, 0, c.G, (const bf16_t*)(ws + WS_ACT), (const bf16_t*)(ws + WS_WDN) + (size_t)l * DM * DFF, (const float*)(ws + WS_X1F), (float*)(ws + WS_Y)); }
        xcd_barrier(bar);
        { const Ctx c = fresh(c0); unsigned char* ws = WSP(); float* out = OUTP(); ph_ln(c, (const float*)(ws + WS_Y), INP(35) + (size_t)l * DM, INP(36) + (size_t)l * DM, (float*)(ws + WS_HF), (bf16_t*)(ws + WS_HB), l == NL - 1 ? out : nullptr, MT, MT); }
        xcd_barrier(bar);
    }
}

extern "C" void kernel_launch(void* const* d_in, const int* in_sizes, int n_in, void* d_out, int out_size, void* d_ws, size_t ws_size, hipStream_t stream) {
    static int grid = 0;
    if (grid == 0) {
        if (n_in != 37 || (size_t)out_size != O_END || ws_size < WS_END) { fprintf(stderr, "kernel_launch: unexpected sizes (n_in %d out %d ws %zu need %zu)\n", n_in, out_size, ws_size, (size_t)WS_END); grid = -1; return; }
        int dev = 0, cus = 0;
        if (hipGetDevice(&dev) != hipSuccess || hipDeviceGetAttribute(&cus, hipDeviceAttributeMultiprocessorCount, dev) != hipSuccess) { grid = -1; return; }
        if (hipFuncSetAttribute((const void*)mega_fwd, hipFuncAttributeMaxDynamicSharedMemorySize, LDS_BYTES) != hipSuccess) { fprintf(stderr, "kernel_launch: hipFuncSetAttribute failed\n"); grid = -1; return; }
        int per_cu = 0;
        if (hipOccupancyMaxActiveBlocksPerMultiprocessor(&per_cu, (const void*)mega_fwd, 512, LDS_BYTES) != hipSuccess || per_cu < 1) { fprintf(stderr, "kernel_launch: occupancy query says %d\n", per_cu); }
        (void)hipGetLastError();
        grid = cus;
    }
    if (grid < 0) return;
    (void)hipMemsetAsync((unsigned char*)d_ws + WS_CTL, 0, XCD_BAR_WORDS * sizeof(unsigned), stream);
    Args a; memset(&a, 0, sizeof a);
    for (int i = 0; i < 37; ++i) a.in[i] = (const float*)d_in[i];
    a.out = (float*)d_out; a.ws = (unsigned char*)d_ws;
    hipLaunchKernelGGL(mega_fwd, dim3(grid), dim3(512), LDS_BYTES, stream, a);
}
```

Measured before the change: 8.862 ms.

## Batch LDS fragment loads before MFMA chains and rebalance phase work across blocks

Across the GLA, SWA, RWKV and GEMM inner loops, all LDS/global fragment loads are hoisted ahead of the MFMA sequences and fenced with sched_barrier, so memory latency overlaps instead of serialising with each MFMA. The GLA/RWKV sequential phases now hand the long prompt-chain units to 32 dedicated blocks and spread sample units only over the side blocks. The softmax moves into the side-block group so it runs concurrently with the sequential scans. Score GEMM and GLA pre start offsets are rotated, and kernel-arg pointers are cast to the global address space. More live fragment registers raise register pressure and may lower occupancy.

Result: faster. 8.674 ms (-2.1%).

```diff
diff --git a/kernel.hip b/kernel.hip
--- a/kernel.hip
+++ b/kernel.hip
@@ -588,7 +588,7 @@
     LAS bf16_t* qr_l = v_l + 64 * 264;
     LAS bf16_t* kr_l = qr_l + 64 * 136;
     const int tid = c.tid, lane = c.lane, r = lane & 15, q = lane >> 4, w = c.wave;
-    for (int u = c.bid; u < GL_NCH; u += c.G) {
+    for (int u = (c.bid + c.G / 2) % c.G; u < GL_NCH; u += c.G) {
         int row0, ntok, h; gla_chunk_info(u, row0, ntok, h);
         for (int i = tid; i < 64 * 16; i += 512) { const int t = i >> 4, rr = i & 15; ga_l[i] = t < ntok ? bf2f(U[(size_t)(row0 + t) * NINP + U_GA + rr]) : 0.f; }
         for (int i = tid; i < 64 * 32; i += 512) { const int t = i >> 5, c8 = i & 31; u32x4 vv = (u32x4){0u, 0u, 0u, 0u};
@@ -630,8 +630,12 @@
 #pragma unroll
           for (int e = 0; e < 2; ++e) { const int ib = (w & 1) * 2 + e; f32x4 d = (f32x4){0.f, 0.f, 0.f, 0.f};
               if (ib <= tb) {
-#pragma unroll
-                  for (int ks = 0; ks < 4; ++ks) d = mma16(*(const LAS bf16x8*)(Kn_l + (ib * 16 + r) * 136 + ks * 32 + q * 8), *(const LAS bf16x8*)(Qd_l + (tb * 16 + r) * 136 + ks * 32 + q * 8), d); }
+                  bf16x8 kf4[4], qf4[4];
+#pragma unroll
+                  for (int ks = 0; ks < 4; ++ks) { kf4[ks] = *(const LAS bf16x8*)(Kn_l + (ib * 16 + r) * 136 + ks * 32 + q * 8); qf4[ks] = *(const LAS bf16x8*)(Qd_l + (tb * 16 + r) * 136 + ks * 32 + q * 8); }
+                  __builtin_amdgcn_sched_barrier(0);
+#pragma unroll
+                  for (int ks = 0; ks < 4; ++ks) d = mma16(kf4[ks], qf4[ks], d); }
               const int t = tb * 16 + r, i0 = ib * 16 + q * 4;
 #pragma unroll
               for (int jj = 0; jj < 4; ++jj) if (i0 + jj > t) d[jj] = 0.f;
@@ -667,7 +671,8 @@
     LAS bf16_t* stg = (LAS bf16_t*)c.lds;
     LAS bf16_t* T_l = stg + 2 * GS_EL;
     const int tid = c.tid, lane = c.lane, r = lane & 15, q = lane >> 4, w = c.wave;
-    for (int u = (c.bid - boff + c.G) % c.G; u < 32 + 512; u += c.G) {
+    const int side = c.bid < 32 ? c.bid : c.bid - 64, nside = c.G - 64;
+    for (int u = (c.bid >= boff && c.bid < boff + 32) ? c.bid - boff : ((c.bid < 32 || c.bid >= 96) ? 32 + side : 32 + 512); u < 32 + 512; u = u < 32 ? 32 + 512 : u + nside) {
         int h, sl, nch, ch0, row0, ntok; const float* sp = nullptr; float* op;
         if (u < 32) { const int b = u >> 4; h = (u >> 2) & 3; sl = u & 3; nch = 64; ch0 = (b * 4 + h) * 64; row0 = b * PS; ntok = 64; op = outP + (size_t)(b * 4 + h) * 32768; }
         else { const int s = u - 32, sq = s >> 4; h = (s >> 2) & 3; sl = s & 3; nch = 1; ch0 = 512 + sq * 4 + h; row0 = MP + sq * SS; ntok = SS; sp = s0 + (size_t)(sq * 4 + h) * 32768; op = outS + (size_t)(sq * 4 + h) * 32768; }
@@ -691,14 +696,22 @@
             { const int rb = w >> 1, t = rb * 16 + r; bf16x8 qf[4], ef[2]; \
               _Pragma("unroll") for (int ks = 0; ks < 4; ++ks) qf[ks] = *(const LAS bf16x8*)(sb + (rb * 16 + r) * 136 + ks * 32 + q * 8); \
               _Pragma("unroll") for (int ks = 0; ks < 2; ++ks) ef[ks] = *(const LAS bf16x8*)(sb + GS_E + (rb * 16 + r) * 72 + ks * 32 + q * 8); \
+              bf16x8 tf[2][4], vf[2][2]; \
+              _Pragma("unroll") for (int e2 = 0; e2 < 2; ++e2) { const int cb = (w & 1) * 2 + e2; \
+                  _Pragma("unroll") for (int ks = 0; ks < 4; ++ks) tf[e2][ks] = *(const LAS bf16x8*)(Tb + (cb * 16 + r) * 136 + ks * 32 + q * 8); \
+                  _Pragma("unroll") for (int ks = 0; ks < 2; ++ks) vf[e2][ks] = *(const LAS bf16x8*)(sb + GS_VT + (cb * 16 + r) * 72 + ks * 32 + q * 8); } \
+              __builtin_amdgcn_sched_barrier(0); \
               _Pragma("unroll") for (int e2 = 0; e2 < 2; ++e2) { const int cb = (w & 1) * 2 + e2; f32x4 y = (f32x4){0.f, 0.f, 0.f, 0.f}; \
-                  _Pragma("unroll") for (int ks = 0; ks < 4; ++ks) y = mma16(*(const LAS bf16x8*)(Tb + (cb * 16 + r) * 136 + ks * 32 + q * 8), qf[ks], y); \
-                  _Pragma("unroll") for (int ks = 0; ks < 2; ++ks) y = mma16(*(const LAS bf16x8*)(sb + GS_VT + (cb * 16 + r) * 72 + ks * 32 + q * 8), ef[ks], y); \
+                  _Pragma("unroll") for (int ks = 0; ks < 4; ++ks) y = mma16(tf[e2][ks], qf[ks], y); \
+                  _Pragma("unroll") for (int ks = 0; ks < 2; ++ks) y = mma16(vf[e2][ks], ef[ks], y); \
                   if (t < ntok) { u32x2 o; o.x = pk2(y[0], y[1]); o.y = pk2(y[2], y[3]); *(u32x2*)(OB + (size_t)(row0 + (ci) * 64 + t) * BW + h * 256 + sl * 64 + cb * 16 + q * 4) = o; } } } \
             { const f32x4 gcv = *(const LAS f32x4*)((const LAS float*)(sb + GS_GC) + w * 16 + q * 4); bf16x8 kf[2]; \
               _Pragma("unroll") for (int ks = 0; ks < 2; ++ks) kf[ks] = *(const LAS bf16x8*)(sb + GS_KH + (w * 16 + r) * 72 + ks * 32 + q * 8); \
+              bf16x8 vs[4][2]; \
+              _Pragma("unroll") for (int vb = 0; vb < 4; ++vb) _Pragma("unroll") for (int ks = 0; ks < 2; ++ks) vs[vb][ks] = *(const LAS bf16x8*)(sb + GS_VT + (vb * 16 + r) * 72 + ks * 32 + q * 8); \
+              __builtin_amdgcn_sched_barrier(0); \
               _Pragma("unroll") for (int vb = 0; vb < 4; ++vb) { acc[vb] = acc[vb] * gcv; \
-                  _Pragma("unroll") for (int ks = 0; ks < 2; ++ks) acc[vb] = mma16(kf[ks], *(const LAS bf16x8*)(sb + GS_VT + (vb * 16 + r) * 72 + ks * 32 + q * 8), acc[vb]); } } \
+                  _Pragma("unroll") for (int ks = 0; ks < 2; ++ks) acc[vb] = mma16(kf[ks], vs[vb][ks], acc[vb]); } } \
         } while (0)
 #pragma unroll 1
         for (int ci = 0; ci < nch; ci += 3) {
@@ -835,10 +848,14 @@
             const size_t qrow = seq0 + qb * 64 + i * 16 + r;
             const bf16x8 qf0 = *(const bf16x8*)(U + qrow * NINP + U_SQ + h * 64 + q * 8), qf1 = *(const bf16x8*)(U + qrow * NINP + U_SQ + h * 64 + 32 + q * 8);
             const int kt0 = i & ~1;
-            f32x4 s[10]; float mx = sink;
-#pragma unroll
-            for (int kt = 0; kt < 10; ++kt) { const LAS bf16_t* kp = K_l + ((kt0 + kt) * 16 + r) * 72 + q * 8;
-                f32x4 d = mma16(*(const LAS bf16x8*)kp, qf0, (f32x4){0.f, 0.f, 0.f, 0.f}); d = mma16(*(const LAS bf16x8*)(kp + 32), qf1, d);
+            f32x4 s[10]; float mx = sink; bf16x8 kfr[5][2];
+#pragma unroll
+            for (int kt = 0; kt < 10; ++kt) { f32x4 d;
+                if (kt % 5 == 0) {
+#pragma unroll
+                    for (int k5 = 0; k5 < 5; ++k5) { const LAS bf16_t* kp = K_l + ((kt0 + kt + k5) * 16 + r) * 72 + q * 8; kfr[k5][0] = *(const LAS bf16x8*)kp; kfr[k5][1] = *(const LAS bf16x8*)(kp + 32); }
+                    __builtin_amdgcn_sched_barrier(0); }
+                d = mma16(kfr[kt % 5][0], qf0, (f32x4){0.f, 0.f, 0.f, 0.f}); d = mma16(kfr[kt % 5][1], qf1, d);
 #pragma unroll
                 for (int jj = 0; jj < 4; ++jj) { const int kl = (kt0 + kt) * 16 + q * 4 + jj, dist = i * 16 + r + 128 - kl;
                     const float v = (dist >= 0 && dist <= 128 && tok0 + kl >= 0) ? d[jj] * 0.125f - slope * (float)dist : -1e30f; d[jj] = v; mx = fmaxf(mx, v); }
@@ -854,9 +871,12 @@
             const float inv = 1.0f / (sum + __expf(sink - mx));
             bf16_t* op = OB + qrow * BW + h * 64 + q * 4;
 #pragma unroll
-            for (int dt = 0; dt < 4; ++dt) { f32x4 o = (f32x4){0.f, 0.f, 0.f, 0.f};
-#pragma unroll
-                for (int kp = 0; kp < 5; ++kp) o = mma16(*(const LAS bf16x8*)(VT_l + (dt * 16 + r) * 200 + (kt0 + 2 * kp) * 16 + q * 8), pf[kp], o);
+            for (int dt = 0; dt < 4; ++dt) { f32x4 o = (f32x4){0.f, 0.f, 0.f, 0.f}; bf16x8 vfr[5];
+#pragma unroll
+                for (int kp = 0; kp < 5; ++kp) vfr[kp] = *(const LAS bf16x8*)(VT_l + (dt * 16 + r) * 200 + (kt0 + 2 * kp) * 16 + q * 8);
+                __builtin_amdgcn_sched_barrier(0);
+#pragma unroll
+                for (int kp = 0; kp < 5; ++kp) o = mma16(vfr[kp], pf[kp], o);
                 u32x2 ov; ov.x = pk2(o[0] * inv, o[1] * inv); ov.y = pk2(o[2] * inv, o[3] * inv); *(u32x2*)(op + dt * 16) = ov; }
         }
         __syncthreads();
@@ -975,11 +995,14 @@
           if (tb * 16 < nstage) {
 #pragma unroll
             for (int e2 = 0; e2 < 2; ++e2) { const int cb = chf * 2 + e2; f32x4 dw = (f32x4){0.f, 0.f, 0.f, 0.f}, da = dw, dg = dw;
-                const bf16_t* wr = LRW + ((size_t)h * 64 + cb * 16 + r) * 256 + q * 8;
-#pragma unroll
-                for (int ks = 0; ks < 2; ++ks) { dw = mma16(*(const bf16x8*)(wr + ks * 32), af[ks], dw); da = mma16(*(const bf16x8*)(wr + 64 + ks * 32), af[2 + ks], da); }
-#pragma unroll
-                for (int ks = 0; ks < 4; ++ks) dg = mma16(*(const bf16x8*)(wr + 128 + ks * 32), af[4 + ks], dg);
+                const bf16_t* wr = LRW + ((size_t)h * 64 + cb * 16 + r) * 256 + q * 8; bf16x8 wf[8];
+#pragma unroll
+                for (int ks = 0; ks < 8; ++ks) wf[ks] = *(const bf16x8*)(wr + ks * 32);
+                __builtin_amdgcn_sched_barrier(0);
+#pragma unroll
+                for (int ks = 0; ks < 2; ++ks) { dw = mma16(wf[ks], af[ks], dw); da = mma16(wf[2 + ks], af[2 + ks], da); }
+#pragma unroll
+                for (int ks = 0; ks < 4; ++ks) dg = mma16(wf[4 + ks], af[4 + ks], dg);
                 const int o = (tb * 16 + r) * 68 + cb * 16 + q * 4;
                 *(LAS f32x4*)(pre_l + o) = dw; *(LAS f32x4*)(pre_l + 64 * 68 + o) = da; *(LAS f32x4*)(pre_l + 2 * 64 * 68 + o) = dg; } } }
         __syncthreads();
@@ -1054,8 +1077,8 @@
         const bf16x8 zfrag = (bf16x8){0, 0, 0, 0, 0, 0, 0, 0};
         for (int id = w; id < nsub * 3; id += 8) { const int s4 = id / 3, prod = id - s4 * 3; f32x4 d = (f32x4){0.f, 0.f, 0.f, 0.f};
             const LAS bf16_t* X = (prod == 1 ? P_l : Bn_l) + (s4 * 16 + r) * 72 + q * 8; const LAS bf16_t* Y = (prod == 0 ? P_l : (prod == 1 ? Kn_l : Q_l)) + (s4 * 16 + r) * 72 + q * 8;
-#pragma unroll
-            for (int ks = 0; ks < 2; ++ks) d = mma16(*(const LAS bf16x8*)(X + ks * 32), *(const LAS bf16x8*)(Y + ks * 32), d);
+            { const bf16x8 x0 = *(const LAS bf16x8*)X, x1 = *(const LAS bf16x8*)(X + 32), y0 = *(const LAS bf16x8*)Y, y1 = *(const LAS bf16x8*)(Y + 32);
+              __builtin_amdgcn_sched_barrier(0); d = mma16(x0, y0, d); d = mma16(x1, y1, d); }
             if (prod == 0) { f32x4 o4;
 #pragma unroll
                 for (int jj = 0; jj < 4; ++jj) o4[jj] = (q * 4 + jj < r) ? d[jj] : 0.f;
@@ -1218,7 +1241,8 @@
 __device__ __forceinline__ void ph_rwkv_seq(const Ctx& c, int boff, const bf16_t* __restrict__ RB, const float* __restrict__ s0, float* __restrict__ outP, float* __restrict__ outS, bf16_t* __restrict__ OB) {
     const int lane = c.lane, r = lane & 15, q = lane >> 4, w = c.wave;
     LAS unsigned char* ring = c.lds;
-    for (int u = (c.bid - boff + c.G) % c.G; u < (PB + SB) * 16; u += c.G) {
+    const int side = c.bid < 32 ? c.bid : c.bid - 64, nside = c.G - 64;
+    for (int u = (c.bid >= boff && c.bid < boff + 32) ? c.bid - boff : ((c.bid < 32 || c.bid >= 96) ? 32 + side : (PB + SB) * 16); u < (PB + SB) * 16; u = u < 32 ? (PB + SB) * 16 : u + nside) {
         const int sq = u >> 4, h = u & 15;
         int nch, ch0, row0, ntok; const float* sp = nullptr; float* op;
         if (sq < PB) { nch = 256; ch0 = (sq * 16 + h) * 256; row0 = sq * PS; ntok = 16; op = outP + (size_t)(sq * 16 + h) * 4096; }
@@ -1246,17 +1270,22 @@
             __builtin_amdgcn_s_barrier();
             for (int ci = 0; ci < nch; ++ci) {
                 const LAS bf16_t* blob = (const LAS bf16_t*)(ring + (ci % RS_SLOTS) * RS_SLOT_B);
-                const bf16x8 t0 = pack_acc(acc[0], acc[1]), t1 = pack_acc(acc[2], acc[3]);
+                bf16x8 mf[4][2], khf[4], qpf[2];
+#pragma unroll
+                for (int kb = 0; kb < 4; ++kb) { mf[kb][0] = *(const LAS bf16x8*)(blob + (kb * 16 + r) * 72 + q * 8); mf[kb][1] = *(const LAS bf16x8*)(blob + (kb * 16 + r) * 72 + 32 + q * 8);
+                    khf[kb] = q < 2 ? *(const LAS bf16x8*)(blob + RB_KHP + (kb * 16 + r) * 24 + q * 8) : zfrag; }
+                qpf[0] = *(const LAS bf16x8*)(blob + RB_QP + r * 72 + q * 8); qpf[1] = *(const LAS bf16x8*)(blob + RB_QP + r * 72 + 32 + q * 8);
                 const bf16x8 vt = q < 2 ? *(const LAS bf16x8*)(blob + RB_VT + (vb * 16 + r) * 24 + q * 8) : zfrag;
                 const bf16x8 ep = q < 2 ? *(const LAS bf16x8*)(blob + RB_EP + r * 24 + q * 8) : zfrag;
-                f32x4 y = mma16(t0, *(const LAS bf16x8*)(blob + RB_QP + r * 72 + q * 8), (f32x4){0.f, 0.f, 0.f, 0.f});
-                y = mma16(t1, *(const LAS bf16x8*)(blob + RB_QP + r * 72 + 32 + q * 8), y);
-                y = mma16(vt, ep, y);
-#pragma unroll
-                for (int kb = 0; kb < 4; ++kb) { f32x4 a = mma16(*(const LAS bf16x8*)(blob + (kb * 16 + r) * 72 + q * 8), t0, (f32x4){0.f, 0.f, 0.f, 0.f});
-                    a = mma16(*(const LAS bf16x8*)(blob + (kb * 16 + r) * 72 + 32 + q * 8), t1, a);
-                    const bf16x8 kh = q < 2 ? *(const LAS bf16x8*)(blob + RB_KHP + (kb * 16 + r) * 24 + q * 8) : zfrag;
-                    acc[kb] = mma16(kh, vt, a); }
+                const bf16x8 t0 = pack_acc(acc[0], acc[1]), t1 = pack_acc(acc[2], acc[3]);
+                __builtin_amdgcn_sched_barrier(0);
+#pragma unroll
+                for (int kb = 0; kb < 4; ++kb) acc[kb] = mma16(mf[kb][0], t0, (f32x4){0.f, 0.f, 0.f, 0.f});
+#pragma unroll
+                for (int kb = 0; kb < 4; ++kb) acc[kb] = mma16(mf[kb][1], t1, acc[kb]);
+#pragma unroll
+                for (int kb = 0; kb < 4; ++kb) acc[kb] = mma16(khf[kb], vt, acc[kb]);
+                f32x4 y = mma16(t0, qpf[0], (f32x4){0.f, 0.f, 0.f, 0.f}); y = mma16(t1, qpf[1], y); y = mma16(vt, ep, y);
                 if (r < ntok) { u32x2 o; o.x = pk2(y[0], y[1]); o.y = pk2(y[2], y[3]); *(u32x2*)(OB + (size_t)(row0 + ci * 16 + r) * BW + h * 64 + vb * 16 + q * 4) = o; }
                 asm volatile("s_waitcnt lgkmcnt(0)" ::: "memory");
                 __builtin_amdgcn_s_barrier();
@@ -1336,6 +1365,7 @@
         const bf16x8 f0 = *(const bf16x8*)(b0 + ks * 32), f1 = *(const bf16x8*)(b1 + ks * 32); bf16x8 af[8];
 #pragma unroll
         for (int m = 0; m < 8; ++m) af[m] = *(const bf16x8*)(ap + (size_t)(m * 16) * LDA + ks * 32);
+        __builtin_amdgcn_sched_barrier(0);
 #pragma unroll
         for (int m = 0; m < 8; ++m) { acc[0][m] = mma16(f0, af[m], acc[0][m]); acc[1][m] = mma16(f1, af[m], acc[1][m]); } }
     __syncthreads();
@@ -1364,6 +1394,7 @@
         const bf16x8 f0 = *(const bf16x8*)(b0 + ks * 32); bf16x8 af[8];
 #pragma unroll
         for (int m = 0; m < 8; ++m) af[m] = *(const bf16x8*)(ap + (size_t)(m * 16) * LDA + ks * 32);
+        __builtin_amdgcn_sched_barrier(0);
 #pragma unroll
         for (int m = 0; m < 8; ++m) acc[m] = mma16(f0, af[m], acc[m]); }
     __syncthreads();
@@ -1425,9 +1456,10 @@
 template <int OFF> __device__ __forceinline__ unsigned long long karg_u64(unsigned long long kargs) {
     unsigned long long p; asm volatile("s_load_dwordx2 %0, %1, %2\n\ts_waitcnt lgkmcnt(0)" : "=s"(p) : "s"(kargs), "n"(OFF) : "memory"); return p;
 }
-#define INP(k) ((const float*)karg_u64<(k) * 8>(kargs))
-#define OUTP() ((float*)karg_u64<37 * 8>(kargs))
-#define WSP() ((unsigned char*)karg_u64<38 * 8>(kargs))
+#define GPTR(T, x) ((T*)(__attribute__((address_space(1))) T*)(x))
+#define INP(k) GPTR(const float, karg_u64<(k) * 8>(kargs))
+#define OUTP() GPTR(float, karg_u64<37 * 8>(kargs))
+#define WSP() GPTR(unsigned char, karg_u64<38 * 8>(kargs))
 
 __global__ void __launch_bounds__(512, 2) mega_fwd(Args a_unused) {
     extern __shared__ __attribute__((aligned(16))) unsigned char lds_raw[];
@@ -1466,7 +1498,7 @@
           ph_rwkv_pre(c, (const bf16_t*)(ws + WS_U), INP(9) + (size_t)l * SB * RWC, INP(17) + (size_t)l * RWC, INP(18) + (size_t)l * BW, INP(19) + (size_t)l * 64 * BW, INP(20) + (size_t)l * BW, INP(21) + (size_t)l * 64 * BW,
                        INP(22) + (size_t)l * 128 * BW, INP(23) + (size_t)l * BW, INP(24) + (size_t)l * BW, INP(25) + (size_t)l * BW, (float*)(ws + WS_RW), (bf16_t*)(ws + WS_RB), (const bf16_t*)(ws + WS_LRW) + (size_t)l * 1024 * 256); }
         { const Ctx c = fresh(c0); unsigned char* ws = WSP();
-          GemmScore g = mk_gemm<GemmScore>(c, (const bf16_t*)(ws + WS_U) + U_MQ, (const bf16_t*)(ws + WS_MKB) + (size_t)l * 512 * 1024);
+          GemmScore g = mk_gemm<GemmScore>(c, (const bf16_t*)(ws + WS_U) + U_MQ, (const bf16_t*)(ws + WS_MKB) + (size_t)l * 512 * 1024); g.c = (c.bid + c.G / 2) % c.G;
           pg8::EpiScore E; E.SC = (float*)(ws + WS_SC); pg8::gemm_phase<GemmScore, pg8::EpiScore, true, true>(c.lds, c.tid, g, E); }
         xcd_barrier(bar);
         { const Ctx c = fresh(c0); unsigned char* ws = WSP(); float* out = OUTP();
@@ -1475,8 +1507,8 @@
         { const Ctx c = fresh(c0); unsigned char* ws = WSP(); float* out = OUTP();
           ph_gla_seq(c, 32, (const bf16_t*)(ws + WS_GLQD), (const bf16_t*)(ws + WS_GLKH), (const bf16_t*)(ws + WS_GLE), (const bf16_t*)(ws + WS_GLVT), (const float*)(ws + WS_GLGC),
                      INP(7) + (size_t)l * SB * 4 * 32768, out + O_GLAP + (size_t)l * PB * 4 * 32768, out + O_GLAS + (size_t)l * SB * 4 * 32768, (bf16_t*)(ws + WS_RAW)); }
-        { const Ctx c = fresh(c0); unsigned char* ws = WSP(); ph_softmax256(c, (const float*)(ws + WS_SC), (bf16_t*)(ws + WS_PB), 8 * 4096); }
         if ((c0.bid < 32 || c0.bid >= 96) && c0.G > 96) {
+        { Ctx c = fresh(c0); c.bid = c.bid < 32 ? c.bid : c.bid - 64; c.G = c.G - 64; unsigned char* ws = WSP(); ph_softmax256(c, (const float*)(ws + WS_SC), (bf16_t*)(ws + WS_PB), 8 * 4096); }
         { Ctx c = fresh(c0); c.bid = c.bid < 32 ? c.bid : c.bid - 64; c.G = c.G - 64; unsigned char* ws = WSP(); ph_swa_prompt(c, (const bf16_t*)(ws + WS_U), INP(16) + (size_t)l * 16, (bf16_t*)(ws + WS_BR) + (size_t)MPAD * BW); }
         { Ctx c = fresh(c0); c.bid = c.bid < 32 ? c.bid : c.bid - 64; c.G = c.G - 64; unsigned char* ws = WSP();
           ph_swa_sample(c, (const bf16_t*)(ws + WS_U), INP(3) + (size_t)l * SB * 16384, INP(4) + (size_t)l * SB * 16384, INP(16) + (size_t)l * 16, (bf16_t*)(ws + WS_BR) + (size_t)MPAD * BW); }
```
